# Performance work log

Measured on AMD Instinct MI355X. Metric: run time of the kernel, lower is better.

Reference implementation:

```python
"""Hybrid decoder trunk: DEPTH layers, each one pre-RMSNorm mixer sub-layer with four
parallel head groups (Hymba-style) that read the same normalised input through ONE
combined input projection and are merged by concatenation into ONE output projection.
  group A: Conformer convolution module (GLU -> causal depthwise conv k=31 -> LayerNorm -> swish -> pointwise)
  group B: S5 complex-diagonal MIMO state space (16 groups x 16 channels, 64 complex states per group)
  group C: LFM2-style short gated convolution  B * conv3(C * x)
  group D: gated DeltaNet (short conv on q/k/v, per-head decay, chunked WY form)
Every group output is multiplied by its own SiLU gate path (Mamba-block widening).
Input x: (BATCH, SEQ, D_MODEL) float32. Output: (BATCH, SEQ, D_MODEL).
"""
import math
import jax, jax.numpy as jnp
from jax import lax

D_MODEL = 1024
BATCH = 4
SEQ = 4096
DEPTH = 4

MIX_WIDTH = D_MODEL
BRANCH = MIX_WIDTH // 4
CONF_KERNEL = 31
S5_GROUP = 16
S5_GROUPS = BRANCH // S5_GROUP
S5_STATE = 64
SC_KERNEL = 3
DN_HEADS = 4
DN_HEAD_DIM = BRANCH // DN_HEADS
DN_CONV = 4
DN_CHUNK = 64
NORM_EPS = 1e-6
IN_WIDTHS = (BRANCH, BRANCH, BRANCH,
             BRANCH, BRANCH,
             BRANCH, BRANCH, BRANCH, BRANCH,
             BRANCH, BRANCH, BRANCH, DN_HEADS, DN_HEADS, BRANCH)
IN_COLS = 13 * BRANCH + 2 * DN_HEADS


def rms_norm(x, g):
    x32 = x.astype(jnp.float32)
    y = x32 * lax.rsqrt(jnp.mean(x32 * x32, axis=-1, keepdims=True) + NORM_EPS)
    return (y * g.astype(jnp.float32)).astype(x.dtype)


def layer_norm(x, g, b):
    x32 = x.astype(jnp.float32)
    mu = jnp.mean(x32, axis=-1, keepdims=True)
    xc = x32 - mu
    y = xc * lax.rsqrt(jnp.mean(xc * xc, axis=-1, keepdims=True) + NORM_EPS)
    return (y * g.astype(jnp.float32) + b.astype(jnp.float32)).astype(x.dtype)


def l2_normalize(x):
    return x * lax.rsqrt(jnp.sum(x * x, axis=-1, keepdims=True) + NORM_EPS)


def causal_depthwise_conv(x, w):
    K, C = w.shape
    return lax.conv_general_dilated(
        x, w[:, None, :], window_strides=(1,), padding=[(K - 1, 0)],
        dimension_numbers=("NWC", "WIO", "NWC"), feature_group_count=C)


def split_columns(p):
    outs, start = [], 0
    for w in IN_WIDTHS:
        outs.append(p[..., start:start + w])
        start += w
    return outs


def conformer_conv_branch(val, gate, conv_w, conv_b, ln_g, ln_b, pw_w, pw_b):
    a = val * jax.nn.sigmoid(gate)
    a = causal_depthwise_conv(a, conv_w) + conv_b
    a = layer_norm(a, ln_g, ln_b)
    a = jax.nn.silu(a)
    return a @ pw_w + pw_b


def s5_branch(u, lam_re, lam_im, b_re, b_im, c_re, c_im, d_skip, log_dt, glu_w, glu_b):
    bsz, L, _ = u.shape
    f32 = jnp.float32
    u32 = u.astype(f32)
    lam = lax.complex(jnp.minimum(lam_re.astype(f32), -1e-4), lam_im.astype(f32))
    dt = jnp.exp(log_dt.astype(f32))[:, None]
    lam_bar = jnp.exp(lam * dt)
    b = lax.complex(b_re.astype(f32), b_im.astype(f32))
    b_bar = ((lam_bar - 1.0) / lam)[..., None] * b
    ug = u32.reshape(bsz, L, S5_GROUPS, S5_GROUP).astype(jnp.complex64)
    bu = jnp.einsum("blgh,gph->blgp", ug, b_bar)
    a = jnp.broadcast_to(lam_bar, bu.shape)

    def combine(e1, e2):
        a1, s1 = e1
        a2, s2 = e2
        return a1 * a2, a2 * s1 + s2

    _, states = lax.associative_scan(combine, (a, bu), axis=1)
    c = lax.complex(c_re.astype(f32), c_im.astype(f32))
    y = jnp.real(jnp.einsum("blgp,ghp->blgh", states, c)).reshape(bsz, L, BRANCH)
    y = y + d_skip.astype(f32) * u32
    y = jax.nn.gelu(y).astype(u.dtype)
    return y * jax.nn.sigmoid(y @ glu_w + glu_b)


def short_conv_branch(bg, cg, xc, conv_w):
    return bg * causal_depthwise_conv(cg * xc, conv_w)


def gated_delta_rule_chunked(q, k, v, beta, g):
    bsz, L, H, dk = q.shape
    dv = v.shape[-1]
    C = DN_CHUNK
    N = L // C

    def chunk(t):
        t = t.reshape(bsz, N, C, H, t.shape[-1])
        return jnp.transpose(t, (1, 0, 3, 2, 4))

    q, k, v = chunk(q), chunk(k), chunk(v)
    beta = chunk(beta[..., None])[..., 0]
    g = chunk(g[..., None])[..., 0]
    gc = jnp.cumsum(g, axis=-1)
    idx = jnp.arange(C)
    causal = idx[:, None] >= idx[None, :]
    strict = idx[:, None] > idx[None, :]
    decay = jnp.exp(jnp.where(causal, gc[..., :, None] - gc[..., None, :], -jnp.inf))
    k_beta = k * beta[..., None]
    lmat = jnp.where(strict, jnp.einsum("nbhid,nbhjd->nbhij", k_beta, k) * decay, 0.0)
    rhs = jnp.concatenate([v * beta[..., None], k_beta * jnp.exp(gc)[..., None]], axis=-1)
    sol = lax.linalg.triangular_solve(lmat + jnp.eye(C, dtype=lmat.dtype), rhs,
                                      left_side=True, lower=True)
    u, w = sol[..., :dv], sol[..., dv:]
    attn = jnp.einsum("nbhid,nbhjd->nbhij", q, k) * decay
    q_dec = q * jnp.exp(gc)[..., None]
    g_last = gc[..., -1]
    k_dec = k * jnp.exp(g_last[..., None] - gc)[..., None]

    def step(S, inp):
        attn_c, u_c, w_c, qd, kd, gl = inp
        v_new = u_c - jnp.einsum("bhik,bhkv->bhiv", w_c, S)
        o = jnp.einsum("bhik,bhkv->bhiv", qd, S) + jnp.einsum("bhij,bhjv->bhiv", attn_c, v_new)
        S = S * jnp.exp(gl)[..., None, None] + jnp.einsum("bhik,bhiv->bhkv", kd, v_new)
        return S, o

    S0 = jnp.zeros((bsz, H, dk, dv), jnp.float32)
    _, o = lax.scan(step, S0, (attn, u, w, q_dec, k_dec, g_last))
    return jnp.transpose(o, (1, 0, 3, 2, 4)).reshape(bsz, L, H, dv)


def deltanet_branch(q, k, v, alpha, beta_logit, conv_w, a_log, dt_bias, norm_g):
    bsz, L, _ = q.shape
    f32 = jnp.float32
    qkv = jax.nn.silu(causal_depthwise_conv(jnp.concatenate([q, k, v], axis=-1), conv_w))
    q, k, v = qkv[..., :BRANCH], qkv[..., BRANCH:2 * BRANCH], qkv[..., 2 * BRANCH:]
    q = q.astype(f32).reshape(bsz, L, DN_HEADS, DN_HEAD_DIM)
    k = k.astype(f32).reshape(bsz, L, DN_HEADS, DN_HEAD_DIM)
    v = v.astype(f32).reshape(bsz, L, DN_HEADS, DN_HEAD_DIM)
    q = l2_normalize(q) * (DN_HEAD_DIM ** -0.5)
    k = l2_normalize(k)
    beta = jax.nn.sigmoid(beta_logit.astype(f32))
    g = -jnp.exp(a_log.astype(f32)) * jax.nn.softplus(alpha.astype(f32) + dt_bias.astype(f32))
    o = gated_delta_rule_chunked(q, k, v, beta, g)
    o = rms_norm(o, norm_g)
    return o.reshape(bsz, L, BRANCH)


def setup_inputs(seed: int = 0) -> dict:
    key = jax.random.key(seed)
    ks = jax.random.split(key, 32)
    f32 = jnp.float32

    def nrm(k, shape, s):
        return jax.random.normal(k, shape, f32) * s

    G, P, H = S5_GROUPS, S5_STATE, S5_GROUP
    x = nrm(ks[0], (BATCH, SEQ, D_MODEL), 1.0)
    norm_g = 1.0 + nrm(ks[1], (DEPTH, D_MODEL), 0.02)
    w_in = nrm(ks[2], (DEPTH, D_MODEL, IN_COLS), D_MODEL ** -0.5)
    a_conv_w = nrm(ks[3], (DEPTH, CONF_KERNEL, BRANCH), CONF_KERNEL ** -0.5)
    a_conv_b = nrm(ks[4], (DEPTH, BRANCH), 0.02)
    a_ln_g = 1.0 + nrm(ks[5], (DEPTH, BRANCH), 0.02)
    a_ln_b = nrm(ks[6], (DEPTH, BRANCH), 0.02)
    a_pw_w = nrm(ks[7], (DEPTH, BRANCH, BRANCH), BRANCH ** -0.5)
    a_pw_b = nrm(ks[8], (DEPTH, BRANCH), 0.02)
    n_idx = jnp.arange(P, dtype=f32)
    s5_lambda_re = -0.5 + nrm(ks[9], (DEPTH, G, P), 0.01)
    s5_lambda_im = math.pi * n_idx + nrm(ks[10], (DEPTH, G, P), 0.01)
    s5_b_re = nrm(ks[11], (DEPTH, G, P, H), (2.0 * H) ** -0.5)
    s5_b_im = nrm(ks[12], (DEPTH, G, P, H), (2.0 * H) ** -0.5)
    s5_c_re = nrm(ks[13], (DEPTH, G, H, P), (2.0 * P) ** -0.5)
    s5_c_im = nrm(ks[14], (DEPTH, G, H, P), (2.0 * P) ** -0.5)
    s5_d = nrm(ks[15], (DEPTH, BRANCH), 0.5)
    s5_log_dt = jax.random.uniform(ks[16], (DEPTH, G), f32, math.log(1e-3), math.log(1e-1))
    s5_glu_w = nrm(ks[17], (DEPTH, BRANCH, BRANCH), BRANCH ** -0.5)
    s5_glu_b = nrm(ks[18], (DEPTH, BRANCH), 0.02)
    c_conv_w = nrm(ks[19], (DEPTH, SC_KERNEL, BRANCH), SC_KERNEL ** -0.5)
    d_conv_w = nrm(ks[20], (DEPTH, DN_CONV, 3 * BRANCH), DN_CONV ** -0.5)
    d_a_log = jnp.log(jax.random.uniform(ks[21], (DEPTH, DN_HEADS), f32, 1.0, 16.0))
    dt0 = jnp.exp(jax.random.uniform(ks[22], (DEPTH, DN_HEADS), f32, math.log(1e-3), math.log(1e-1)))
    d_dt_bias = dt0 + jnp.log(-jnp.expm1(-dt0))
    d_norm_g = 1.0 + nrm(ks[23], (DEPTH, DN_HEAD_DIM), 0.02)
    w_out = nrm(ks[24], (DEPTH, MIX_WIDTH, D_MODEL), MIX_WIDTH ** -0.5)
    final_g = 1.0 + nrm(ks[25], (D_MODEL,), 0.02)
    return {"x": x, "norm_g": norm_g, "w_in": w_in,
            "a_conv_w": a_conv_w, "a_conv_b": a_conv_b, "a_ln_g": a_ln_g, "a_ln_b": a_ln_b,
            "a_pw_w": a_pw_w, "a_pw_b": a_pw_b,
            "s5_lambda_re": s5_lambda_re, "s5_lambda_im": s5_lambda_im,
            "s5_b_re": s5_b_re, "s5_b_im": s5_b_im, "s5_c_re": s5_c_re, "s5_c_im": s5_c_im,
            "s5_d": s5_d, "s5_log_dt": s5_log_dt, "s5_glu_w": s5_glu_w, "s5_glu_b": s5_glu_b,
            "c_conv_w": c_conv_w,
            "d_conv_w": d_conv_w, "d_a_log": d_a_log, "d_dt_bias": d_dt_bias, "d_norm_g": d_norm_g,
            "w_out": w_out, "final_g": final_g}


def reference(x, norm_g, w_in, a_conv_w, a_conv_b, a_ln_g, a_ln_b, a_pw_w, a_pw_b,
              s5_lambda_re, s5_lambda_im, s5_b_re, s5_b_im, s5_c_re, s5_c_im,
              s5_d, s5_log_dt, s5_glu_w, s5_glu_b, c_conv_w,
              d_conv_w, d_a_log, d_dt_bias, d_norm_g, w_out, final_g):
    for l in range(DEPTH):
        h = rms_norm(x, norm_g[l])
        proj = h @ w_in[l]
        (a_val, a_gate, a_z, b_u, b_z, c_b, c_c, c_x, c_z,
         d_q, d_k, d_v, d_alpha, d_beta, d_z) = split_columns(proj)
        ya = conformer_conv_branch(a_val, a_gate, a_conv_w[l], a_conv_b[l], a_ln_g[l],
                                   a_ln_b[l], a_pw_w[l], a_pw_b[l]) * jax.nn.silu(a_z)
        yb = s5_branch(b_u, s5_lambda_re[l], s5_lambda_im[l], s5_b_re[l], s5_b_im[l],
                       s5_c_re[l], s5_c_im[l], s5_d[l], s5_log_dt[l],
                       s5_glu_w[l], s5_glu_b[l]) * jax.nn.silu(b_z)
        yc = short_conv_branch(c_b, c_c, c_x, c_conv_w[l]) * jax.nn.silu(c_z)
        yd = deltanet_branch(d_q, d_k, d_v, d_alpha, d_beta, d_conv_w[l], d_a_log[l],
                             d_dt_bias[l], d_norm_g[l]).astype(x.dtype) * jax.nn.silu(d_z)
        mixed = jnp.concatenate([ya, yb.astype(x.dtype), yc, yd], axis=-1)
        x = x + mixed @ w_out[l]
    return rms_norm(x, final_g)
```

## Files before the change

kernel.hip:

```cpp
#include <hip/hip_runtime.h>
#include <cstdio>
#include <cstdint>
namespace pg8 {
#define PG8_LAS __attribute__((address_space(3)))
typedef unsigned short bf16_t;
typedef short bf16x8 __attribute__((ext_vector_type(8)));
typedef float f32x4 __attribute__((ext_vector_type(4)));
typedef unsigned u32x4 __attribute__((ext_vector_type(4)));
constexpr int BM = 256, BK = 64, HALF = 128, HTB = HALF * BK * 2  , STAGE_BYTES = 8 * HTB, NXCD = 8, WGM = 8;

__host__ __device__ __forceinline__ int lds_byte(int r, int c) { const int st = (r >> 4) * 2 + (c >> 5), rr = r & 15, cc = c & 31, ob = rr * 64 + cc * 2; return st * 1024 + (ob ^ (((ob >> 9) & 1) << 5)); }
__host__ __device__ __forceinline__ void stage_rc(int b, int& R, int& C) { const int st = b / 1024, sb = b % 1024, swz = sb ^ (((sb >> 9) & 1) << 5); R = (st >> 1) * 16 + swz / 64; C = (st & 1) * 32 + (swz % 64) / 2; }
__host__ __device__ __forceinline__ int perm32(int rho) { const int n = rho >> 4, i = rho & 15; return 8 * (i >> 2) + 4 * n + (i & 3); }

struct Unit { int pm, pn; };
struct Gemm { const bf16_t* A; const bf16_t* Bt; int M, N, K; };

struct StaticOrder {
    int nM, nN, nwg, G, c;
    __host__ __device__ void init(int M, int N, int G_, int c_) { nM = M / BM; nN = N / BM; nwg = nM * nN; G = G_; c = c_; }
    __host__ __device__ bool next(int i, Unit& u) const {
        const long L = (long)i * G + c; if (L >= nwg) return false;
        int wgid = (int)L; { const int q = nwg / NXCD, r = nwg % NXCD, xcd = wgid % NXCD, off = wgid / NXCD; wgid = (xcd < r ? xcd * (q + 1) : r * (q + 1) + (xcd - r) * q) + off; }
        const int nig = WGM * nN, gid = wgid / nig, fm = gid * WGM, gsz = (nM - fm) < WGM ? (nM - fm) : WGM;
        u.pm = fm + ((wgid % nig) % gsz); u.pn = (wgid % nig) / gsz; return true;
    }
    __device__ __forceinline__ void a_ready(const Unit&) const {}
    __device__ __forceinline__ void done(const Unit&) const {}
};

__device__ __forceinline__ unsigned cvt_pk_bf16(float lo, float hi) { unsigned r; asm volatile("v_cvt_pk_bf16_f32 %0, %1, %2" : "=v"(r) : "v"(lo), "v"(hi)); return r; }
typedef unsigned u32x2 __attribute__((ext_vector_type(2)));

struct EpiInProj {
    static constexpr bool PERM = true, AFTER_DRAIN = false;
    bf16_t* P; const float* part; int cofs;
    __device__ __forceinline__ void operator()(const f32x4 (&acc)[2][2][4][2], const Unit& u, int wr, int wc, int fr, int fq) const {
        const int row0 = u.pm * BM + wr * 64 + fr;
        const int col0 = cofs + u.pn * BM + wc * 32 + 8 * fq;
#pragma unroll
        for (int ai = 0; ai < 2; ++ai)
#pragma unroll
            for (int m = 0; m < 4; ++m) {
                const int row = row0 + ai * HALF + m * 16;
                const f32x4* pp = (const f32x4*)(part + (size_t)row * 16);
                const f32x4 p0 = pp[0], p1 = pp[1], p2 = pp[2], p3 = pp[3];
                const float ss = ((p0[0] + p0[1]) + (p0[2] + p0[3])) + ((p1[0] + p1[1]) + (p1[2] + p1[3])) + ((p2[0] + p2[1]) + (p2[2] + p2[3])) + ((p3[0] + p3[1]) + (p3[2] + p3[3]));
                const float rstd = __builtin_amdgcn_rsqf(ss * (1.0f / 1024.0f) + 1e-6f);
                {
                    bf16_t* rowp = P + (size_t)row * 3328 + col0;
#pragma unroll
                    for (int bj = 0; bj < 2; ++bj) { const f32x4 v0 = acc[ai][bj][m][0] * rstd, v1 = acc[ai][bj][m][1] * rstd;
                        u32x4 w; w.x = cvt_pk_bf16(v0[0], v0[1]); w.y = cvt_pk_bf16(v0[2], v0[3]); w.z = cvt_pk_bf16(v1[0], v1[1]); w.w = cvt_pk_bf16(v1[2], v1[3]);
                        *(u32x4*)(rowp + bj * HALF) = w; }
                }
            }
    }
};

struct EpiOutProj {
    static constexpr bool PERM = false, AFTER_DRAIN = false;
    bf16_t* xb; bf16_t* xb2; float* part; int last;
    __device__ __forceinline__ void operator()(const f32x4 (&acc)[2][2][4][2], const Unit& u, int wr, int wc, int fr, int fq) const {
        const int row0 = u.pm * BM + wr * 64 + fr, col0 = u.pn * BM + wc * 32 + 4 * fq;
#pragma unroll
        for (int ai = 0; ai < 2; ++ai)
#pragma unroll
            for (int m = 0; m < 4; ++m) {
                const int row = row0 + ai * HALF + m * 16;
                float ss = 0.f;
#pragma unroll
                for (int bj = 0; bj < 2; ++bj)
#pragma unroll
                    for (int n = 0; n < 2; ++n) {
                        const size_t off = (size_t)row * 1024 + col0 + bj * HALF + n * 16;
                        const u32x2 xo = *(const u32x2*)(xb + off);
                        f32x4 v = acc[ai][bj][m][n];
                        v[0] += __builtin_bit_cast(float, xo.x << 16); v[1] += __builtin_bit_cast(float, xo.x & 0xffff0000u);
                        v[2] += __builtin_bit_cast(float, xo.y << 16); v[3] += __builtin_bit_cast(float, xo.y & 0xffff0000u);
                        ss += (v[0] * v[0] + v[1] * v[1]) + (v[2] * v[2] + v[3] * v[3]);
                        { u32x2 w; w.x = cvt_pk_bf16(v[0], v[1]); w.y = cvt_pk_bf16(v[2], v[3]); *(u32x2*)((last ? xb2 : xb) + off) = w; }
                    }
                ss += __shfl_xor(ss, 16); ss += __shfl_xor(ss, 32);
                if (fq == 0) part[(size_t)row * 16 + u.pn * 4 + wc] = ss;
            }
    }
};

template <class Epi, class Sched, bool ALIGN_EPI = false, bool SP2 = false>
__device__ __forceinline__ void gemm_phase(PG8_LAS unsigned char* lds, const Gemm g, const Sched& S, const Epi& E, int tid_in) {
    int tid_ = tid_in; asm volatile("" : "+v"(tid_));
    const int tid = tid_, wid = __builtin_amdgcn_readfirstlane(tid >> 6), lane = tid & 63, wr = wid >> 2, wc = wid & 3, fr = lane & 15, fq = lane >> 4;
    const int K = g.K, nt = K / BK;
    unsigned voffA[2], voffB[2];
#pragma unroll
    for (int i = 0; i < 2; ++i) { int R, C; stage_rc(tid * 16 + i * 8192, R, C); const int Rb = Epi::PERM ? ((R & ~31) + perm32(R & 31)) : R;
        voffA[i] = (unsigned)(R * K + C) * 2u; voffB[i] = (unsigned)(Rb * K + C) * 2u; }
    const size_t kstep = (size_t)(BK * 2);
    const size_t hstep = (size_t)HALF * K * 2;
    const size_t tstep = 2 * hstep;
    const unsigned ldsw = (unsigned)wid * 1024u;
    const int aoff = lds_byte(wr * 64 + fr, fq * 8), boff = lds_byte(wc * 32 + fr, fq * 8);
#define PG8_SA(b, h) (((b) * 2 + (h)) * HTB)
#define PG8_SB(b, h) ((4 + (b) * 2 + (h)) * HTB)
#define PG8_STAGE(bufoff, gbase, voff) do { _Pragma("unroll") for (int _i = 0; _i < 2; ++_i) \
        __builtin_amdgcn_global_load_lds((const unsigned*)((const char*)(gbase) + (voff)[_i]), (PG8_LAS unsigned*)(lds + (bufoff) + ldsw + _i * 8192), 16, 0, 0); } while (0)
#define PG8_LDA(dst, b, h) do { _Pragma("unroll") for (int m = 0; m < 4; ++m) _Pragma("unroll") for (int k = 0; k < 2; ++k) dst[m][k] = *(const PG8_LAS bf16x8*)(lds + PG8_SA(b, h) + aoff + m * 2048 + k * 1024); } while (0)
#define PG8_LDB(dst, b, h) do { _Pragma("unroll") for (int n = 0; n < 2; ++n) _Pragma("unroll") for (int k = 0; k < 2; ++k) dst[n][k] = *(const PG8_LAS bf16x8*)(lds + PG8_SB(b, h) + boff + n * 2048 + k * 1024); } while (0)
#define PG8_MMA(ai, bj, At, Bt) do { __builtin_amdgcn_s_setprio(1); _Pragma("unroll") for (int m = 0; m < 4; ++m) _Pragma("unroll") for (int n = 0; n < 2; ++n) _Pragma("unroll") for (int k = 0; k < 2; ++k) \
        acc[ai][bj][m][n] = __builtin_amdgcn_mfma_f32_16x16x32_bf16(Bt[n][k], At[m][k], acc[ai][bj][m][n], 0, 0, 0); __builtin_amdgcn_s_setprio(0); } while (0)
#define PG8_WAIT_V(n) asm volatile("s_waitcnt vmcnt(" #n ")" ::: "memory")
#define PG8_WAIT_L(n) asm volatile("s_waitcnt lgkmcnt(" #n ")" ::: "memory")
#define PG8_BAR __builtin_amdgcn_s_barrier()
#define PG8_SCHED __builtin_amdgcn_sched_barrier(0)
    Unit cur, nxt; int ui = 0;
    if (!S.next(0, cur)) return;
    f32x4 acc[2][2][4][2];
#pragma unroll
    for (int a = 0; a < 2; ++a)
#pragma unroll
        for (int b = 0; b < 2; ++b)
#pragma unroll
            for (int m = 0; m < 4; ++m)
#pragma unroll
                for (int n = 0; n < 2; ++n) acc[a][b][m][n] = (f32x4){0.f, 0.f, 0.f, 0.f};
    bf16x8 At[4][2], B0[2][2], B1[2][2];
    const char* cA = (const char*)g.A + (size_t)cur.pm * tstep; const char* cB = (const char*)g.Bt + (size_t)cur.pn * tstep;
    S.a_ready(cur);
    if constexpr (SP2) {
        PG8_STAGE(PG8_SB(0, 0), cB, voffB); PG8_STAGE(PG8_SB(0, 1), cB + hstep, voffB); PG8_STAGE(PG8_SA(0, 0), cA, voffA); PG8_STAGE(PG8_SA(0, 1), cA + hstep, voffA);
        if (wr == 1) PG8_BAR;
        PG8_WAIT_V(2); PG8_BAR;
        PG8_STAGE(PG8_SB(1, 0), cB + kstep, voffB); PG8_STAGE(PG8_SA(1, 0), cA + kstep, voffA); PG8_STAGE(PG8_SB(1, 1), cB + hstep + kstep, voffB);
        PG8_WAIT_V(6); PG8_BAR;
    } else {
        PG8_STAGE(PG8_SB(0, 0), cB, voffB); PG8_STAGE(PG8_SA(0, 0), cA, voffA); PG8_STAGE(PG8_SB(0, 1), cB + hstep, voffB); PG8_STAGE(PG8_SA(0, 1), cA + hstep, voffA);
        if (wr == 1) PG8_BAR;
        PG8_WAIT_V(4); PG8_BAR;
        PG8_STAGE(PG8_SB(1, 0), cB + kstep, voffB); PG8_STAGE(PG8_SA(1, 0), cA + kstep, voffA); PG8_STAGE(PG8_SB(1, 1), cB + hstep + kstep, voffB);
        PG8_WAIT_V(6); PG8_BAR;
    }
    for (;;) {
        const bool has_next = S.next(ui + 1, nxt);
        const char* nA = has_next ? (const char*)g.A + (size_t)nxt.pm * tstep : cA; const char* nB = has_next ? (const char*)g.Bt + (size_t)nxt.pn * tstep : cB;
        for (int t = 0; t < nt; t += 2) {
            const bool last = (t == nt - 2);
            const char* a1 = cA + (size_t)(t + 1) * kstep;
            const char* a2 = last ? nA : cA + (size_t)(t + 2) * kstep; const char* b2 = last ? nB : cB + (size_t)(t + 2) * kstep;
            const char* a3 = a2 + kstep; const char* b3 = b2 + kstep;
            if (last && has_next) S.a_ready(nxt);
            if constexpr (SP2) {
            PG8_LDB(B0, 0, 0); PG8_LDB(B1, 0, 1); PG8_SCHED; PG8_LDA(At, 0, 0); PG8_STAGE(PG8_SA(1, 1), a1 + hstep, voffA);
            PG8_WAIT_V(8); PG8_WAIT_L(0); PG8_BAR; PG8_MMA(0, 0, At, B0); PG8_MMA(0, 1, At, B1); PG8_BAR; PG8_SCHED;
            PG8_LDA(At, 0, 1); PG8_STAGE(PG8_SB(0, 0), b2, voffB); PG8_STAGE(PG8_SB(0, 1), b2 + hstep, voffB); PG8_STAGE(PG8_SA(0, 0), a2, voffA);
            PG8_WAIT_V(8); PG8_WAIT_L(0); PG8_BAR; PG8_MMA(1, 0, At, B0); PG8_MMA(1, 1, At, B1); PG8_BAR; PG8_SCHED;
            PG8_LDB(B0, 1, 0); PG8_LDB(B1, 1, 1); PG8_SCHED; PG8_LDA(At, 1, 0); PG8_STAGE(PG8_SA(0, 1), a2 + hstep, voffA);
            PG8_WAIT_V(8); PG8_WAIT_L(0); PG8_BAR; PG8_MMA(0, 0, At, B0); PG8_MMA(0, 1, At, B1); PG8_BAR; PG8_SCHED;
            PG8_LDA(At, 1, 1); PG8_STAGE(PG8_SB(1, 0), b3, voffB); PG8_STAGE(PG8_SB(1, 1), b3 + hstep, voffB); PG8_STAGE(PG8_SA(1, 0), a3, voffA);
            PG8_WAIT_V(8); PG8_WAIT_L(0); PG8_BAR; PG8_MMA(1, 0, At, B0); PG8_MMA(1, 1, At, B1); PG8_BAR; PG8_SCHED;
            } else {
            PG8_LDB(B0, 0, 0); PG8_SCHED; PG8_LDA(At, 0, 0); PG8_STAGE(PG8_SA(1, 1), a1 + hstep, voffA);
            PG8_WAIT_L(8); PG8_BAR; PG8_WAIT_L(0); PG8_MMA(0, 0, At, B0); PG8_BAR; PG8_SCHED;
            PG8_LDB(B1, 0, 1); PG8_STAGE(PG8_SB(0, 0), b2, voffB);
            PG8_BAR; PG8_WAIT_L(0); PG8_MMA(0, 1, At, B1); PG8_BAR;
            PG8_LDA(At, 0, 1); PG8_STAGE(PG8_SA(0, 0), a2, voffA);
            PG8_BAR; PG8_WAIT_L(0); PG8_MMA(1, 0, At, B0); PG8_BAR; PG8_SCHED;
            PG8_STAGE(PG8_SB(0, 1), b2 + hstep, voffB);
            PG8_WAIT_V(6); PG8_BAR; PG8_MMA(1, 1, At, B1); PG8_BAR;
            PG8_LDB(B0, 1, 0); PG8_SCHED; PG8_LDA(At, 1, 0); PG8_STAGE(PG8_SA(0, 1), a2 + hstep, voffA);
            PG8_WAIT_L(8); PG8_BAR; PG8_WAIT_L(0); PG8_MMA(0, 0, At, B0); PG8_BAR; PG8_SCHED;
            PG8_LDB(B1, 1, 1); PG8_STAGE(PG8_SB(1, 0), b3, voffB);
            PG8_BAR; PG8_WAIT_L(0); PG8_MMA(0, 1, At, B1); PG8_BAR;
            PG8_LDA(At, 1, 1); PG8_STAGE(PG8_SA(1, 0), a3, voffA);
            PG8_BAR; PG8_WAIT_L(0); PG8_MMA(1, 0, At, B0); PG8_BAR; PG8_SCHED;
            PG8_STAGE(PG8_SB(1, 1), b3 + hstep, voffB);
            PG8_WAIT_V(6); PG8_BAR; PG8_MMA(1, 1, At, B1); PG8_BAR;
            }
        }
        if constexpr (ALIGN_EPI) { if (wr == 0) PG8_BAR; }
        if constexpr (!Epi::AFTER_DRAIN) { E(acc, cur, wr, wc, fr, fq); S.done(cur); }
        if (!has_next) break;
#pragma unroll
        for (int a = 0; a < 2; ++a)
#pragma unroll
            for (int b = 0; b < 2; ++b)
#pragma unroll
                for (int m = 0; m < 4; ++m)
#pragma unroll
                    for (int n = 0; n < 2; ++n) acc[a][b][m][n] = (f32x4){0.f, 0.f, 0.f, 0.f};
        cur = nxt; cA = nA; cB = nB; ++ui;
        if constexpr (ALIGN_EPI) { if (wr == 1) PG8_BAR; }
    }
    PG8_WAIT_V(0);
    if constexpr (!ALIGN_EPI) { if (wr == 0) PG8_BAR; }
    PG8_BAR;
    if constexpr (Epi::AFTER_DRAIN) { E.fused(acc, cur, wr, wc, fr, fq, lds, wid, lane); S.done(cur); }
#undef PG8_SA
#undef PG8_SB
#undef PG8_STAGE
#undef PG8_LDA
#undef PG8_LDB
#undef PG8_MMA
#undef PG8_WAIT_V
#undef PG8_WAIT_L
#undef PG8_BAR
#undef PG8_SCHED
}
}

constexpr int NWAVES = 8;
constexpr int BATCH = 4, SEQ = 4096, DM = 1024, DEPTH = 4, BR = 256;
constexpr int MTOK = BATCH * SEQ;
constexpr int IN_COLS = 3336, NPAD = 3584, PLD = 3328;
constexpr int C_AVAL = 0, C_AGATE = 256, C_AZ = 512, C_BU = 768, C_BZ = 1024, C_CB = 1280, C_CC = 1536, C_CX = 1792, C_CZ = 2048,
              C_DQ = 2304, C_DK = 2560, C_DV = 2816, C_DZ = 3072;

constexpr size_t MiB = 1u << 20;
constexpr size_t WS_CTL = 0, CTL_ZERO_BYTES = 1 * MiB;
constexpr size_t WS_WIN = 2 * MiB;
constexpr size_t WIN_BYTES = (size_t)NPAD * DM * 2;
constexpr size_t WS_WOUT = 30 * MiB;
constexpr size_t WS_SMALL = 38 * MiB;
constexpr size_t WS_S5TAB = 39 * MiB;
constexpr size_t WS_PROJ = 60 * MiB;
constexpr size_t WS_AB = 164 * MiB;
constexpr size_t WS_PART = 165 * MiB;
constexpr size_t WS_MIXED = 166 * MiB;
constexpr size_t WS_XB = 198 * MiB;
constexpr size_t WS_SCR = 198 * MiB;
constexpr size_t WS_MISC = 238 * MiB;
constexpr size_t WS_END = 256 * MiB;

constexpr int CW_BAR = 4096;
constexpr int LDS_BYTES = 147456;
constexpr int RING_BYTES = 131072, LDSCTL_OFF = RING_BYTES, MISC_OFF = LDSCTL_OFF + 320;

#define GAS __attribute__((address_space(1)))
#define LAS __attribute__((address_space(3)))
typedef unsigned short bf16;
typedef unsigned v4u __attribute__((ext_vector_type(4)));
typedef unsigned v2u __attribute__((ext_vector_type(2)));
typedef float f32x4 __attribute__((ext_vector_type(4)));
typedef short bf16x8 __attribute__((ext_vector_type(8)));
#define LDS_WAIT() asm volatile("s_waitcnt lgkmcnt(0)" ::: "memory")
#define VM_WAIT() asm volatile("s_waitcnt vmcnt(0)" ::: "memory")
typedef __bf16 bf16x2h __attribute__((ext_vector_type(2)));
typedef float f32x2h __attribute__((ext_vector_type(2)));
__device__ __forceinline__ unsigned pk2(float lo, float hi) { return __builtin_bit_cast(unsigned, __builtin_convertvector((f32x2h){lo, hi}, bf16x2h)); }
__device__ __forceinline__ unsigned f2bf(float f) { return pk2(f, 0.f) & 0xffffu; }
__device__ __forceinline__ float bf2f(unsigned short u) { return __builtin_bit_cast(float, (unsigned)u << 16); }
__device__ __forceinline__ float bflo(unsigned u) { return __builtin_bit_cast(float, u << 16); }
__device__ __forceinline__ float bfhi(unsigned u) { return __builtin_bit_cast(float, u & 0xffff0000u); }
__device__ __forceinline__ float rcpf_(float x) { return __builtin_amdgcn_rcpf(x); }
__device__ __forceinline__ float rsqf_(float x) { return __builtin_amdgcn_rsqf(x); }
__device__ __forceinline__ float sigmoidf_(float x) { return rcpf_(1.0f + __expf(-x)); }
__device__ __forceinline__ float siluf_(float x) { return x * rcpf_(1.0f + __expf(-x)); }
__device__ __forceinline__ float geluf_(float x) { const float u = 0.7978845608028654f * (x + 0.044715f * x * x * x); return x * rcpf_(1.0f + __expf(-2.0f * u)); }
__device__ __forceinline__ float softplusf_(float x) { return x > 20.f ? x : log1pf(expf(x)); }
__device__ __forceinline__ float wave_sum(float v) {
#pragma unroll
    for (int o = 1; o < 64; o <<= 1) v += __shfl_xor(v, o);
    return v;
}

#define XB_TMO      128
#define XB_XCNT(j)  (256  + 64 * (j))
#define XB_XSUB(j)  (1280 + 64 * (j))
#define XB_XGEN(j)  (2304 + 64 * (j))
#define XB_TOP      3328
#define XB_TOPGEN   3392
#define XCD_BAR_WORDS 3456
#define XB_SPIN_CAP (1u << 24)

__device__ __forceinline__ unsigned xb_ld(unsigned* p)              { return __hip_atomic_load(p, __ATOMIC_RELAXED, __HIP_MEMORY_SCOPE_AGENT); }
__device__ __forceinline__ unsigned xb_add(unsigned* p, unsigned v) { return __hip_atomic_fetch_add(p, v, __ATOMIC_RELAXED, __HIP_MEMORY_SCOPE_AGENT); }
__device__ __forceinline__ unsigned xb_xcc_id() { return (unsigned)__builtin_amdgcn_s_getreg((3 << 11) | 20) & 0xFu; }
#define XB_SPIN(cond, bar) do { unsigned _sp = 0; while (cond) { __builtin_amdgcn_s_sleep(1); \
    if ((++_sp & 255u) == 0u) { if (xb_ld(&(bar)[XB_TMO])) break; if (_sp > XB_SPIN_CAP) { atomicAdd(&(bar)[XB_TMO], 1u); break; } } } } while (0)

struct XcdBarrier {
    unsigned* bar; unsigned x;
    volatile LAS unsigned* st;
};

__device__ __forceinline__ XcdBarrier xcd_barrier_post(unsigned* bar, volatile LAS unsigned* st) {
    XcdBarrier b; b.bar = bar; b.x = xb_xcc_id(); b.st = st;
    if (threadIdx.x == 0) (void)xb_add(&bar[XB_XCNT(b.x)], 1u);
    return b;
}
__device__ __forceinline__ void xcd_barrier_complete(unsigned* bar, unsigned x, unsigned& nloc, unsigned& nx) {
    const unsigned G = gridDim.x * gridDim.y * gridDim.z;
    unsigned sum, cnt, mine, sp = 0u;
    for (;;) {
        sum = 0u; cnt = 0u; mine = 0u;
#pragma unroll
        for (unsigned j = 0; j < 16; ++j) { const unsigned c = xb_ld(&bar[XB_XCNT(j)]); sum += c; cnt += (c > 0u) ? 1u : 0u; mine = (j == x) ? c : mine; }
        if (sum == G) break;
        __builtin_amdgcn_s_sleep(1);
        if ((++sp & 255u) == 0u) { if (xb_ld(&bar[XB_TMO])) break; if (sp > XB_SPIN_CAP) { atomicAdd(&bar[XB_TMO], 1u); break; } }
    }
    nloc = mine > 0u ? mine : 1u; nx = cnt > 0u ? cnt : 1u;
}

__device__ __forceinline__ void xcd_barrier(const XcdBarrier& b) {
    asm volatile("s_waitcnt vmcnt(0)" ::: "memory");
    __syncthreads();
    if (threadIdx.x == 0) {
        unsigned* bar = b.bar;
        __builtin_amdgcn_s_waitcnt(0);
        unsigned nloc = b.st[0], nx = b.st[1];
        if (nloc == 0u) { xcd_barrier_complete(bar, b.x, nloc, nx); b.st[0] = nloc; b.st[1] = nx; }
        const unsigned old = xb_add(&bar[XB_XSUB(b.x)], 1u);
        const unsigned gen = old / nloc;
        if (old + 1u == (gen + 1u) * nloc) {
            __builtin_amdgcn_fence(__ATOMIC_RELEASE, "agent");
            asm volatile("s_waitcnt vmcnt(0)" ::: "memory");
            const unsigned og = xb_add(&bar[XB_TOP], 1u);
            const unsigned tg = og / nx;
            if (og + 1u == (tg + 1u) * nx) xb_add(&bar[XB_TOPGEN], 1u);
            else XB_SPIN(xb_ld(&bar[XB_TOPGEN]) == tg, bar);
            __builtin_amdgcn_fence(__ATOMIC_ACQUIRE, "agent");
            xb_add(&bar[XB_XGEN(b.x)], 1u);
            asm volatile("s_waitcnt vmcnt(0)" ::: "memory");
        } else {
            XB_SPIN(xb_ld(&bar[XB_XGEN(b.x)]) == gen, bar);
            __builtin_amdgcn_fence(__ATOMIC_ACQUIRE, "agent");
            asm volatile("s_waitcnt vmcnt(0)" ::: "memory");
        }
    }
    __syncthreads();
}


struct Args { const float* in[26]; float* out; unsigned char* ws; int ph_lo, ph_hi, layer, pad; };
enum { I_X = 0, I_NORMG, I_WIN, I_ACW, I_ACB, I_ALG, I_ALB, I_APW, I_APB, I_LRE, I_LIM, I_BRE, I_BIM, I_CRE, I_CIM, I_S5D, I_LOGDT, I_GLUW, I_GLUB,
       I_CCW, I_DCW, I_ALOG, I_DTB, I_DNG, I_WOUT, I_FING };

__device__ __forceinline__ const float* inptr(int i) {
    typedef const float* cfp;
    const __attribute__((address_space(4))) cfp* base = (const __attribute__((address_space(4))) cfp*)__builtin_amdgcn_kernarg_segment_ptr();
    asm volatile("" : "+s"(i));
    return (const float*)(const GAS float*)base[i];
}
__device__ __forceinline__ int win_dest(int n) { return n < 3072 ? n : (n < 3080 ? n + 256 : n - 8); }
__device__ __forceinline__ void p0_transpose_item(const float* W, int K, int N, bf16* WT, LAS float* scr, int item, int lane, const float* gs, bool perm) {
    const int nblk = (N + 31) / 32, kb = item / nblk, nb = item % nblk, k0 = 64 * kb, n0 = 32 * nb;
    float tv[32];
#pragma unroll
    for (int i = 0; i < 32; ++i) { const int kk = 2 * i + (lane >> 5); const int n = n0 + (lane & 31);
        tv[i] = (n < N) ? W[(size_t)(k0 + kk) * N + n] : 0.f; }
    const float g0 = gs ? gs[k0 + (lane >> 5) + 2 * (lane & 31)] : 1.f;
#pragma unroll
    for (int i = 0; i < 32; ++i) { const int kk = 2 * i + (lane >> 5);
        const float g = __shfl(g0, i + (lane & 32));
        scr[kk * 33 + (lane & 31)] = tv[i] * g; }
    LDS_WAIT(); asm volatile("" ::: "memory");
    const int c = lane & 7;
#pragma unroll
    for (int j = 0; j < 4; ++j) { const int nl = (lane >> 3) + 8 * j; const int n = n0 + nl; const LAS float* s = scr + (8 * c) * 33 + nl;
        v4u o; o.x = pk2(s[0 * 33], s[1 * 33]); o.y = pk2(s[2 * 33], s[3 * 33]); o.z = pk2(s[4 * 33], s[5 * 33]); o.w = pk2(s[6 * 33], s[7 * 33]);
        if (n < N) { const int dn = perm ? win_dest(n) : n; *(GAS v4u*)(WT + (size_t)dn * K + k0 + 8 * c) = o; } }
    LDS_WAIT(); asm volatile("" ::: "memory");
}

__device__ __forceinline__ void phase_prologue(const Args& a, unsigned char* ws, LAS unsigned char* lds, int gw, int NGW, int wave, int lane) {
    LAS float* scr = (LAS float*)(lds + wave * 16384);
    constexpr int I_WIN_L = (DM / 64) * ((IN_COLS + 31) / 32);
    constexpr int I_WOUT_L = (DM / 64) * (DM / 32);
    constexpr int I_SM_L = (BR / 64) * (BR / 32);
    constexpr int PER_L = I_WIN_L + I_WOUT_L + 2 * I_SM_L;
    for (int rnd = 0; ; ++rnd) {
        const int it = gw + rnd * NGW; if (it >= DEPTH * PER_L) break;
        const int l = it / PER_L; int r = it % PER_L;
        if (r < I_WIN_L) { p0_transpose_item(inptr(I_WIN) + (size_t)l * DM * IN_COLS, DM, IN_COLS, (bf16*)(ws + WS_WIN + l * WIN_BYTES), scr, r, lane, inptr(I_NORMG) + l * DM, true); continue; } r -= I_WIN_L;
        if (r < I_WOUT_L) { p0_transpose_item(inptr(I_WOUT) + (size_t)l * DM * DM, DM, DM, (bf16*)(ws + WS_WOUT + (size_t)l * 2 * MiB), scr, r, lane, nullptr, false); continue; } r -= I_WOUT_L;
        if (r < I_SM_L) { p0_transpose_item(inptr(I_APW) + (size_t)l * BR * BR, BR, BR, (bf16*)(ws + WS_SMALL + (size_t)l * 262144), scr, r, lane, nullptr, false); continue; } r -= I_SM_L;
        p0_transpose_item(inptr(I_GLUW) + (size_t)l * BR * BR, BR, BR, (bf16*)(ws + WS_SMALL + (size_t)l * 262144 + 131072), scr, r, lane, nullptr, false);
    }
    for (int it = gw; it < DEPTH * (NPAD - IN_COLS); it += NGW) {
        const int l = it / (NPAD - IN_COLS), r = IN_COLS + it % (NPAD - IN_COLS);
        GAS v4u* p = (GAS v4u*)(ws + WS_WIN + l * WIN_BYTES + (size_t)r * DM * 2);
        p[lane] = (v4u){0u, 0u, 0u, 0u}; p[lane + 64] = (v4u){0u, 0u, 0u, 0u};
    }
    const float* x = inptr(I_X); bf16* xb = (bf16*)a.out; float* part = (float*)(ws + WS_PART);
    for (int m = gw; m < MTOK; m += NGW) {
        const GAS f32x4* xr = (const GAS f32x4*)(x + (size_t)m * DM) + lane;
        f32x4 v[4]; float s = 0.f;
#pragma unroll
        for (int j = 0; j < 4; ++j) { v[j] = xr[64 * j]; s += (v[j][0] * v[j][0] + v[j][1] * v[j][1]) + (v[j][2] * v[j][2] + v[j][3] * v[j][3]); }
        s = wave_sum(s);
        GAS v2u* o8 = (GAS v2u*)(xb + (size_t)m * DM) + lane;
#pragma unroll
        for (int j = 0; j < 4; ++j) { v2u w; w.x = pk2(v[j][0], v[j][1]); w.y = pk2(v[j][2], v[j][3]); o8[64 * j] = w; }
        if (lane < 16) part[(size_t)m * 16 + lane] = (lane == 0) ? s : 0.f;
    }
}

__device__ __forceinline__ void phase_final_norm(const Args& a, const bf16* xl, int gw, int NGW, int lane) {
    const float* fg = inptr(I_FING);
    f32x4 g[4];
#pragma unroll
    for (int j = 0; j < 4; ++j) g[j] = ((const GAS f32x4*)fg)[lane + 64 * j];
    for (int m = gw; m < MTOK; m += NGW) {
        const GAS v2u* xr = (const GAS v2u*)(xl + (size_t)m * DM) + lane;
        GAS f32x4* orow = (GAS f32x4*)(a.out + (size_t)m * DM) + lane;
        f32x4 v[4]; float s = 0.f;
#pragma unroll
        for (int j = 0; j < 4; ++j) { const v2u w = xr[64 * j]; v[j] = (f32x4){bflo(w.x), bfhi(w.x), bflo(w.y), bfhi(w.y)}; s += (v[j][0] * v[j][0] + v[j][1] * v[j][1]) + (v[j][2] * v[j][2] + v[j][3] * v[j][3]); }
        s = wave_sum(s);
        const float rstd = rsqf_(s * (1.0f / DM) + 1e-6f);
#pragma unroll
        for (int j = 0; j < 4; ++j) orow[64 * j] = v[j] * rstd * g[j];
    }
}


constexpr size_t MISC_SP = 0, MISC_BT = 8 * MiB, MISC_XLOC = 16 * MiB, CTL_EGL = 512 * 1024;
constexpr int DNL_WAVE_LDS = 65024;
#define MFMA16(a, b, c) __builtin_amdgcn_mfma_f32_16x16x32_bf16(a, b, c, 0, 0, 0)
__device__ __forceinline__ v2u pack4(const f32x4 v) { v2u w; w.x = pk2(v[0], v[1]); w.y = pk2(v[2], v[3]); return w; }
__device__ __forceinline__ bf16x8 pack8(const f32x4 a, const f32x4 b) { v4u w; w.x = pk2(a[0], a[1]); w.y = pk2(a[2], a[3]); w.z = pk2(b[0], b[1]); w.w = pk2(b[2], b[3]); return __builtin_bit_cast(bf16x8, w); }
__device__ __forceinline__ void unpack8(const v4u r, float (&x)[8]) { x[0] = bflo(r.x); x[1] = bfhi(r.x); x[2] = bflo(r.y); x[3] = bfhi(r.y); x[4] = bflo(r.z); x[5] = bfhi(r.z); x[6] = bflo(r.w); x[7] = bfhi(r.w); }

constexpr size_t S5G_BYTES = 335872;
constexpr int S5_POW = 0, S5_KT = 36864, S5_CC = 69632, S5_BM = 73728;
typedef float f32x2v __attribute__((ext_vector_type(2)));

__device__ __forceinline__ f32x2v cmul_(f32x2v a, f32x2v b) { return (f32x2v){a.x * b.x - a.y * b.y, a.x * b.y + a.y * b.x}; }
__device__ __forceinline__ void s5_tables(unsigned char* ws, LAS unsigned char* lds, int item, int tid) {
    const int lg = item >> 2, q = item & 3;
    unsigned char* tb = ws + WS_S5TAB + (size_t)lg * S5G_BYTES;
    f32x2v* gPOW = (f32x2v*)(tb + S5_POW); bf16* gKT = (bf16*)(tb + S5_KT); bf16* gCC = (bf16*)(tb + S5_CC); bf16* gBM = (bf16*)(tb + S5_BM);
    LAS f32x2v* POWs = (LAS f32x2v*)lds; LAS f32x2v* BBs = (LAS f32x2v*)(lds + 33280); LAS f32x2v* Cs = (LAS f32x2v*)(lds + 41472);
    const float* lre = inptr(I_LRE) + lg * 64; const float* lim = inptr(I_LIM) + lg * 64;
    __syncthreads();
    const float dt = expf(inptr(I_LOGDT)[lg]);
    float lr_[2], li_[2], br_[2], bi_[2], cr_[2], ci_[2];
#pragma unroll
    for (int k = 0; k < 2; ++k) { const int e = tid + 512 * k, p = e >> 4, h = e & 15;
        lr_[k] = fminf(lre[p], -1e-4f); li_[k] = lim[p]; br_[k] = inptr(I_BRE)[(lg * 64 + p) * 16 + h]; bi_[k] = inptr(I_BIM)[(lg * 64 + p) * 16 + h];
        cr_[k] = inptr(I_CRE)[lg * 1024 + e]; ci_[k] = inptr(I_CIM)[lg * 1024 + e]; }
    {
        const int p = tid & 63, j = tid >> 6; const float lr = fminf(lre[p], -1e-4f) * dt, li = lim[p] * dt;
        const float mag = expf(lr); float sn, cs; sincosf(li, &sn, &cs);
        const f32x2v l1 = (f32x2v){mag * cs, mag * sn}, l2 = cmul_(l1, l1), l4 = cmul_(l2, l2), l8 = cmul_(l4, l4);
        f32x2v cur = (f32x2v){1.f, 0.f};
        if (j & 1) cur = cmul_(cur, l1);
        if (j & 2) cur = cmul_(cur, l2);
        if (j & 4) cur = cmul_(cur, l4);
#pragma unroll
        for (int i = 0; i < 9; ++i) {
            const int t = j + 8 * i;
            if (t <= 64) { POWs[t * 64 + p] = cur; if (q == 0) gPOW[t * 64 + p] = cur; }
            cur = cmul_(cur, l8);
        }
    }
#pragma unroll
    for (int k = 0; k < 2; ++k) { const int e = tid + 512 * k; const float lr = lr_[k], li = li_[k];
        const float mag = expf(lr * dt); float sn, cs; sincosf(li * dt, &sn, &cs);
        const float ar = mag * cs - 1.f, ai = mag * sn, den = lr * lr + li * li;
        const float cfr = (ar * lr + ai * li) / den, cfi = (ai * lr - ar * li) / den;
        BBs[e] = (f32x2v){cfr * br_[k] - cfi * bi_[k], cfr * bi_[k] + cfi * br_[k]};
        Cs[e] = (f32x2v){cr_[k], ci_[k]}; }
    __syncthreads();
    {
        const int wv = tid >> 6, ln_ = tid & 15, gq_ = (tid >> 4) & 3;
        bf16x8 bh[4], bl[4];
#pragma unroll
        for (int ks = 0; ks < 4; ++ks) {
            const LAS f32x4* pq = (const LAS f32x4*)(POWs + (16 * q + ln_) * 64 + 16 * ks + 4 * gq_);
            const f32x4 v0 = pq[0], v1 = pq[1];
            v4u hi, lo;
            hi.x = pk2(v0[0], v0[1]); hi.y = pk2(v0[2], v0[3]); hi.z = pk2(v1[0], v1[1]); hi.w = pk2(v1[2], v1[3]);
            lo.x = pk2(v0[0] - bflo(hi.x), v0[1] - bfhi(hi.x)); lo.y = pk2(v0[2] - bflo(hi.y), v0[3] - bfhi(hi.y)); lo.z = pk2(v1[0] - bflo(hi.z), v1[1] - bfhi(hi.z)); lo.w = pk2(v1[2] - bflo(hi.w), v1[3] - bfhi(hi.w));
            bh[ks] = __builtin_bit_cast(bf16x8, hi); bl[ks] = __builtin_bit_cast(bf16x8, lo);
        }
        bf16x8 ah[2][4], al[2][4];
#pragma unroll
        for (int mt2 = 0; mt2 < 2; ++mt2)
#pragma unroll
            for (int ks = 0; ks < 4; ++ks) {
                float x[8];
#pragma unroll
                for (int j = 0; j < 4; ++j) { const int pp = 16 * ks + 4 * gq_ + j; const f32x2v c = Cs[(2 * wv + mt2) * 64 + pp], bb = BBs[pp * 16 + ln_];
                    x[2 * j] = c.x * bb.x - c.y * bb.y; x[2 * j + 1] = -(c.x * bb.y + c.y * bb.x); }
                v4u hi, lo;
                hi.x = pk2(x[0], x[1]); hi.y = pk2(x[2], x[3]); hi.z = pk2(x[4], x[5]); hi.w = pk2(x[6], x[7]);
                lo.x = pk2(x[0] - bflo(hi.x), x[1] - bfhi(hi.x)); lo.y = pk2(x[2] - bflo(hi.y), x[3] - bfhi(hi.y)); lo.z = pk2(x[4] - bflo(hi.z), x[5] - bfhi(hi.z)); lo.w = pk2(x[6] - bflo(hi.w), x[7] - bfhi(hi.w));
                ah[mt2][ks] = __builtin_bit_cast(bf16x8, hi); al[mt2][ks] = __builtin_bit_cast(bf16x8, lo);
            }
        __builtin_amdgcn_sched_barrier(0);
#pragma unroll
        for (int mt2 = 0; mt2 < 2; ++mt2) {
            f32x4 acc = (f32x4){0.f, 0.f, 0.f, 0.f};
#pragma unroll
            for (int ks = 0; ks < 4; ++ks) { acc = MFMA16(al[mt2][ks], bh[ks], acc); acc = MFMA16(ah[mt2][ks], bl[ks], acc); acc = MFMA16(ah[mt2][ks], bh[ks], acc); }
            *(v2u*)(gKT + ((2 * wv + mt2) * 64 + 16 * q + ln_) * 16 + 4 * gq_) = pack4(acc);
        }
        __builtin_amdgcn_sched_barrier(0);
    }
#pragma unroll 2
    for (int k = 0; k < 4; ++k) {
        const int u = tid + 512 * k, cl = u & 31, p = u >> 5, chunk = 32 * q + cl, sx = chunk >> 1, h0 = (chunk & 1) * 8;
        const f32x2v pw = POWs[(63 - sx) * 64 + p];
        float vr[8], vi[8];
#pragma unroll
        for (int e = 0; e < 8; ++e) { const f32x2v bb = BBs[p * 16 + h0 + e]; vr[e] = pw.x * bb.x - pw.y * bb.y; vi[e] = pw.x * bb.y + pw.y * bb.x; }
        v4u w; w.x = pk2(vr[0], vr[1]); w.y = pk2(vr[2], vr[3]); w.z = pk2(vr[4], vr[5]); w.w = pk2(vr[6], vr[7]);
        *(v4u*)(gBM + (size_t)(2 * p) * 1024 + chunk * 8) = w;
        w.x = pk2(vi[0], vi[1]); w.y = pk2(vi[2], vi[3]); w.z = pk2(vi[4], vi[5]); w.w = pk2(vi[6], vi[7]);
        *(v4u*)(gBM + (size_t)(2 * p + 1) * 1024 + chunk * 8) = w;
    }
    if (q == 0) {
        for (int k = 0; k < 4; ++k) {
            const int e = tid + 512 * k, h = e >> 7, k2 = e & 127, p = k2 >> 1, ri = k2 & 1;
            const f32x2v c = Cs[h * 64 + p];
            gCC[e] = (bf16)f2bf(ri ? -c.y : c.x);
        }
    }
}

__device__ __forceinline__ void s5_xloc(int l, unsigned char* ws, int item, int wave, int lane) {
    asm volatile("" : "+v"(lane));
    const int g = item >> 4, cs = item & 15, gq = lane >> 4, ln = lane & 15;
    const bf16* proj = (const bf16*)(ws + WS_PROJ);
    const bf16* gBM = (const bf16*)(ws + WS_S5TAB + (size_t)(l * 16 + g) * S5G_BYTES + S5_BM);
    const bf16* ap = gBM + (size_t)(16 * wave + ln) * 1024 + 8 * gq;
    const bf16* bp = proj + (size_t)((cs * 16 + ln) * 64 + (gq >> 1)) * PLD + C_BU + g * 16 + 8 * (gq & 1);
    f32x4 acc = (f32x4){0.f, 0.f, 0.f, 0.f};
#pragma unroll 8
    for (int ks = 0; ks < 32; ++ks) {
        const bf16x8 a = *(const bf16x8*)(ap + 32 * ks);
        const bf16x8 b = *(const bf16x8*)(bp + (size_t)(2 * ks) * PLD);
        acc = MFMA16(a, b, acc);
    }
    float* xl = (float*)(ws + WS_MISC + MISC_XLOC) + ((size_t)(cs * 16 + ln) * 16 + g) * 128 + 16 * wave + 4 * gq;
    *(f32x4*)xl = acc;
}

__device__ __forceinline__ void s5_scan(int l, unsigned char* ws, int e) {
    const int b = e >> 10, g = (e >> 6) & 15, p = e & 63;
    const f32x2v lc = ((const f32x2v*)(ws + WS_S5TAB + (size_t)(l * 16 + g) * S5G_BYTES + S5_POW))[64 * 64 + p];
    f32x2v* xp = (f32x2v*)((float*)(ws + WS_MISC + MISC_XLOC) + ((size_t)(b * 64) * 16 + g) * 128) + p;
    float xr = 0.f, xi = 0.f;
#pragma unroll 1
    for (int n0 = 0; n0 < 64; n0 += 32) {
        f32x2v v[32];
#pragma unroll
        for (int j = 0; j < 32; ++j) v[j] = xp[(size_t)(n0 + j) * 1024];
#pragma unroll
        for (int j = 0; j < 32; ++j) {
            xp[(size_t)(n0 + j) * 1024] = (f32x2v){xr, xi};
            const float nr = lc.x * xr - lc.y * xi + v[j].x, ni = lc.x * xi + lc.y * xr + v[j].y; xr = nr; xi = ni;
        }
    }
}

constexpr int S5O_YL = 65536, S5O_YLD = 528;
#define S5_LOADB(dst, kp, qb) do { _Pragma("unroll") for (int q_ = 0; q_ < 16; ++q_) dst[q_] = *(const bf16x8*)((kp) + 32 * ((qb) + q_)); } while (0)
#define S5_TOEP(src, ub, qb) do { _Pragma("unroll") for (int q_ = 0; q_ < 8; ++q_) { _Pragma("unroll") for (int mt = 0; mt < 4; ++mt) { if (8 * mt + 7 >= (qb) + q_) { \
        const bf16x8 afr_ = *(const LAS bf16x8*)((ub) + (16 * mt - 2 * ((qb) + q_)) * 32); acc[mt] = MFMA16(afr_, src[q_], acc[mt]); \
        if (mt < 3) acc[mt < 3 ? mt + 1 : 3] = MFMA16(afr_, src[q_ + 8], acc[mt < 3 ? mt + 1 : 3]); } } } } while (0)
__device__ __forceinline__ void s5_state_epi(int l, unsigned char* ws, const unsigned char* tb, const float* xin, const LAS unsigned char* UL, LAS unsigned char* YL, int g, f32x4 (&acc)[4], int gq, int ln) {
    const bf16* gCC = (const bf16*)(tb + S5_CC); const float* gPOW = (const float*)(tb + S5_POW);
    {
        bf16x8 cfr[4]; f32x4 z0[4], z1[4], l0[4], l1[4];
#pragma unroll
        for (int ks = 0; ks < 4; ++ks) {
            cfr[ks] = *(const bf16x8*)(gCC + ln * 128 + 32 * ks + 8 * gq);
            const f32x4 x0 = *(const f32x4*)(xin + 2 * (16 * ks + 4 * gq)), x1 = *(const f32x4*)(xin + 2 * (16 * ks + 4 * gq) + 4);
            const float* pp = gPOW + ((ln + 1) * 64 + 16 * ks + 4 * gq) * 2;
            const f32x4 p0 = *(const f32x4*)pp, p1 = *(const f32x4*)(pp + 4);
            const float* lp = gPOW + (16 * 64 + 16 * ks + 4 * gq) * 2;
            l0[ks] = *(const f32x4*)lp; l1[ks] = *(const f32x4*)(lp + 4);
            z0[ks] = (f32x4){p0[0] * x0[0] - p0[1] * x0[1], p0[0] * x0[1] + p0[1] * x0[0], p0[2] * x0[2] - p0[3] * x0[3], p0[2] * x0[3] + p0[3] * x0[2]};
            z1[ks] = (f32x4){p1[0] * x1[0] - p1[1] * x1[1], p1[0] * x1[1] + p1[1] * x1[0], p1[2] * x1[2] - p1[3] * x1[3], p1[2] * x1[3] + p1[3] * x1[2]};
        }
#pragma unroll
        for (int mt = 0; mt < 4; ++mt) {
#pragma unroll
            for (int ks = 0; ks < 4; ++ks) {
                acc[mt] = MFMA16(pack8(z0[ks], z1[ks]), cfr[ks], acc[mt]);
                if (mt < 3) {
                    const f32x4 a = z0[ks], b2 = z1[ks], la = l0[ks], lb = l1[ks];
                    z0[ks] = (f32x4){la[0] * a[0] - la[1] * a[1], la[0] * a[1] + la[1] * a[0], la[2] * a[2] - la[3] * a[3], la[2] * a[3] + la[3] * a[2]};
                    z1[ks] = (f32x4){lb[0] * b2[0] - lb[1] * b2[1], lb[0] * b2[1] + lb[1] * b2[0], lb[2] * b2[2] - lb[3] * b2[3], lb[2] * b2[3] + lb[3] * b2[2]};
                }
            }
        }
    }
    const float dsk = inptr(I_S5D)[l * 256 + g * 16 + ln];
#pragma unroll
    for (int mt = 0; mt < 4; ++mt)
#pragma unroll
        for (int r = 0; r < 4; ++r) {
            const int t = 16 * mt + 4 * gq + r;
            const float u = bf2f(*(const LAS unsigned short*)(UL + (64 + t) * 32 + ln * 2));
            *(LAS unsigned short*)(YL + t * S5O_YLD + (g * 16 + ln) * 2) = (unsigned short)f2bf(geluf_(acc[mt][r] + dsk * u));
        }
}
__device__ __forceinline__ void s5_out(int l, unsigned char* ws, LAS unsigned char* lds, int ci, int wave, int lane) {
    asm volatile("" : "+v"(lane));
    const int gq = lane >> 4, ln = lane & 15;
    const bf16* proj = (const bf16*)(ws + WS_PROJ); bf16* mixed = (bf16*)(ws + WS_MIXED);
    const size_t tok0 = (size_t)ci * 64;
    LAS unsigned char* UL0 = lds + wave * 8192; LAS unsigned char* UL1 = UL0 + 4096; LAS unsigned char* YL = lds + S5O_YL;
    const int g0 = 2 * wave, g1 = g0 + 1;
    const unsigned char* tb0 = ws + WS_S5TAB + (size_t)(l * 16 + g0) * S5G_BYTES; const unsigned char* tb1 = tb0 + S5G_BYTES;
    const bf16* kp0 = (const bf16*)(tb0 + S5_KT) + (ln * 64 + (gq >> 1)) * 16 + 8 * (gq & 1);
    const bf16* kp1 = (const bf16*)(tb1 + S5_KT) + (ln * 64 + (gq >> 1)) * 16 + 8 * (gq & 1);
    const float* xin0 = (const float*)(ws + WS_MISC + MISC_XLOC) + ((size_t)ci * 16 + g0) * 128;
    bf16x8 bA[16], bB[16];
    S5_LOADB(bA, kp0, 0);
    const bf16* up = proj + (tok0 + lane) * PLD + C_BU + g0 * 16;
    const v4u u00 = *(const v4u*)up, u01 = *(const v4u*)(up + 8), u10 = *(const v4u*)(up + 16), u11 = *(const v4u*)(up + 24);
    __syncthreads();
    const v4u z4 = (v4u){0u, 0u, 0u, 0u};
    *(LAS v4u*)(UL0 + lane * 32) = z4; *(LAS v4u*)(UL0 + lane * 32 + 16) = z4; *(LAS v4u*)(UL1 + lane * 32) = z4; *(LAS v4u*)(UL1 + lane * 32 + 16) = z4;
    *(LAS v4u*)(UL0 + (64 + lane) * 32) = u00; *(LAS v4u*)(UL0 + (64 + lane) * 32 + 16) = u01;
    *(LAS v4u*)(UL1 + (64 + lane) * 32) = u10; *(LAS v4u*)(UL1 + (64 + lane) * 32 + 16) = u11;
    S5_LOADB(bB, kp0, 16);
    LDS_WAIT();
    const LAS unsigned char* ub0 = UL0 + (64 + ln - (gq >> 1)) * 32 + 16 * (gq & 1);
    const LAS unsigned char* ub1 = UL1 + (64 + ln - (gq >> 1)) * 32 + 16 * (gq & 1);
    {
        f32x4 acc[4];
#pragma unroll
        for (int mt = 0; mt < 4; ++mt) acc[mt] = (f32x4){0.f, 0.f, 0.f, 0.f};
        S5_TOEP(bA, ub0, 0);
        S5_LOADB(bA, kp1, 0);
        S5_TOEP(bB, ub0, 16);
        __builtin_amdgcn_sched_barrier(0);
        s5_state_epi(l, ws, tb0, xin0, UL0, YL, g0, acc, gq, ln);
        __builtin_amdgcn_sched_barrier(0);
    }
    {
        f32x4 acc[4];
#pragma unroll
        for (int mt = 0; mt < 4; ++mt) acc[mt] = (f32x4){0.f, 0.f, 0.f, 0.f};
        S5_LOADB(bB, kp1, 16);
        S5_TOEP(bA, ub1, 0);
        S5_TOEP(bB, ub1, 16);
        __builtin_amdgcn_sched_barrier(0);
        s5_state_epi(l, ws, tb1, xin0 + 128, UL1, YL, g1, acc, gq, ln);
        __builtin_amdgcn_sched_barrier(0);
    }
    const bf16* gw = (const bf16*)(ws + WS_SMALL + (size_t)l * 262144 + 131072);
    const float* gb = inptr(I_GLUB) + l * 256;
    bf16x8 afr[8], afr1[8]; v2u zv[2][4];
#pragma unroll
    for (int ks = 0; ks < 8; ++ks) afr[ks] = *(const bf16x8*)(gw + (size_t)(32 * wave + ln) * 256 + 32 * ks + 8 * gq);
#pragma unroll
    for (int nt2 = 0; nt2 < 2; ++nt2)
#pragma unroll
        for (int tt = 0; tt < 4; ++tt) zv[nt2][tt] = *(const v2u*)(proj + (tok0 + 16 * tt + ln) * PLD + C_BZ + 32 * wave + 16 * nt2 + 4 * gq);
    LDS_WAIT(); __syncthreads();
#pragma unroll
    for (int nt2 = 0; nt2 < 2; ++nt2) {
        const int n0 = 32 * wave + 16 * nt2;
        f32x4 acc[4];
#pragma unroll
        for (int tt = 0; tt < 4; ++tt) acc[tt] = (f32x4){0.f, 0.f, 0.f, 0.f};
        if (nt2 == 0) {
#pragma unroll
            for (int ks = 0; ks < 8; ++ks) afr1[ks] = *(const bf16x8*)(gw + (size_t)(32 * wave + 16 + ln) * 256 + 32 * ks + 8 * gq);
        }
#pragma unroll
        for (int ks = 0; ks < 8; ++ks) {
#pragma unroll
            for (int tt = 0; tt < 4; ++tt) {
                const bf16x8 bfr = *(const LAS bf16x8*)(YL + (16 * tt + ln) * S5O_YLD + (32 * ks + 8 * gq) * 2);
                acc[tt] = MFMA16(nt2 ? afr1[ks] : afr[ks], bfr, acc[tt]);
            }
        }
        const f32x4 bias = *(const f32x4*)(gb + n0 + 4 * gq);
#pragma unroll
        for (int tt = 0; tt < 4; ++tt) {
            const int t = 16 * tt + ln; const int nn = n0 + 4 * gq;
            const v2u yv = *(const LAS v2u*)(YL + t * S5O_YLD + nn * 2);
            const v2u z = zv[nt2][tt];
            f32x4 o;
            o[0] = bflo(yv.x) * sigmoidf_(acc[tt][0] + bias[0]) * siluf_(bflo(z.x));
            o[1] = bfhi(yv.x) * sigmoidf_(acc[tt][1] + bias[1]) * siluf_(bfhi(z.x));
            o[2] = bflo(yv.y) * sigmoidf_(acc[tt][2] + bias[2]) * siluf_(bflo(z.y));
            o[3] = bfhi(yv.y) * sigmoidf_(acc[tt][3] + bias[3]) * siluf_(bfhi(z.y));
            *(v2u*)(mixed + (tok0 + t) * DM + 256 + nn) = pack4(o);
        }
    }
}
constexpr int AB_CV = 49152, AB_ACTLD = 528;
__device__ __forceinline__ void a_branch(int l, unsigned char* ws, LAS unsigned char* lds, int ci, int tid) {
    asm volatile("" : "+v"(tid));
    const int lane = tid & 63, wave = tid >> 6, gq = lane >> 4, ln = lane & 15;
    const bf16* proj = (const bf16*)(ws + WS_PROJ); bf16* mixed = (bf16*)(ws + WS_MIXED);
    const size_t tok0 = (size_t)ci * 64; const int n = ci & 63;
    LAS unsigned char* AT = lds; LAS float* CV = (LAS float*)(lds + AB_CV); LAS unsigned char* ACT = lds;
    __syncthreads();
    {
        const int c8 = tid & 31, r0 = tid >> 5;
        v4u rv[6], rg[6];
#pragma unroll
        for (int ps = 0; ps < 6; ++ps) {
            const int rr = r0 + 16 * ps;
            rv[ps] = (v4u){0u, 0u, 0u, 0u}; rg[ps] = (v4u){0u, 0u, 0u, 0u};
            if (rr < 94 && (n > 0 || rr >= 30)) { const bf16* p = proj + (tok0 + rr - 30) * PLD + c8 * 8; rv[ps] = *(const v4u*)(p + C_AVAL); rg[ps] = *(const v4u*)(p + C_AGATE); }
        }
#pragma unroll
        for (int ps = 0; ps < 6; ++ps) {
            const int rr = r0 + 16 * ps;
            if (rr < 94) {
                float v[8], gt[8]; unpack8(rv[ps], v); unpack8(rg[ps], gt);
#pragma unroll
                for (int e = 0; e < 8; ++e) v[e] *= sigmoidf_(gt[e]);
                v4u w; w.x = pk2(v[0], v[1]); w.y = pk2(v[2], v[3]); w.z = pk2(v[4], v[5]); w.w = pk2(v[6], v[7]);
                *(LAS v4u*)(AT + rr * 512 + c8 * 16) = w;
            }
        }
    }
    __syncthreads();
    {
        const int c = tid & 255, th = tid >> 8;
        const float* cw = inptr(I_ACW) + l * 31 * 256 + c;
        float w[31];
#pragma unroll
        for (int k = 0; k < 31; ++k) w[k] = cw[k * 256];
        const float bias = inptr(I_ACB)[l * 256 + c];
        float out[32];
#pragma unroll
        for (int i = 0; i < 32; ++i) out[i] = bias;
#pragma unroll
        for (int rr = 0; rr < 62; ++rr) {
            const float a = bf2f(*(const LAS unsigned short*)(AT + (32 * th + rr) * 512 + c * 2));
#pragma unroll
            for (int i = 0; i < 32; ++i) { const int k = rr - i; if (k >= 0 && k < 31) out[i] += w[k] * a; }
        }
#pragma unroll
        for (int i = 0; i < 32; ++i) CV[(32 * th + i) * 256 + c] = out[i];
    }
    __syncthreads();
    {
        const f32x4 lg = *(const f32x4*)(inptr(I_ALG) + l * 256 + lane * 4), lb = *(const f32x4*)(inptr(I_ALB) + l * 256 + lane * 4);
        f32x4 v[8]; float sm[8];
#pragma unroll
        for (int j = 0; j < 8; ++j) { v[j] = *(const LAS f32x4*)(CV + (wave * 8 + j) * 256 + lane * 4); sm[j] = (v[j][0] + v[j][1]) + (v[j][2] + v[j][3]); }
#pragma unroll
        for (int o = 1; o < 64; o <<= 1)
#pragma unroll
            for (int j = 0; j < 8; ++j) sm[j] += __shfl_xor(sm[j], o);
#pragma unroll
        for (int j = 0; j < 8; ++j) { v[j] = v[j] - sm[j] * (1.f / 256.f); sm[j] = (v[j][0] * v[j][0] + v[j][1] * v[j][1]) + (v[j][2] * v[j][2] + v[j][3] * v[j][3]); }
#pragma unroll
        for (int o = 1; o < 64; o <<= 1)
#pragma unroll
            for (int j = 0; j < 8; ++j) sm[j] += __shfl_xor(sm[j], o);
#pragma unroll
        for (int j = 0; j < 8; ++j) {
            const float rs = rsqf_(sm[j] * (1.f / 256.f) + 1e-6f);
            f32x4 y = v[j] * rs * lg + lb;
            y[0] = siluf_(y[0]); y[1] = siluf_(y[1]); y[2] = siluf_(y[2]); y[3] = siluf_(y[3]);
            *(LAS v2u*)(ACT + (wave * 8 + j) * AB_ACTLD + lane * 8) = pack4(y);
        }
    }
    __syncthreads();
    const bf16* gw = (const bf16*)(ws + WS_SMALL + (size_t)l * 262144);
    const float* gb = inptr(I_APB) + l * 256;
    bf16x8 afr[2][8]; v2u zv[2][4];
#pragma unroll
    for (int nt2 = 0; nt2 < 2; ++nt2) {
#pragma unroll
        for (int ks = 0; ks < 8; ++ks) afr[nt2][ks] = *(const bf16x8*)(gw + (size_t)(32 * wave + 16 * nt2 + ln) * 256 + 32 * ks + 8 * gq);
#pragma unroll
        for (int tt = 0; tt < 4; ++tt) zv[nt2][tt] = *(const v2u*)(proj + (tok0 + 16 * tt + ln) * PLD + C_AZ + 32 * wave + 16 * nt2 + 4 * gq);
    }
#pragma unroll
    for (int nt2 = 0; nt2 < 2; ++nt2) {
        const int n0 = 32 * wave + 16 * nt2;
        f32x4 acc[4];
#pragma unroll
        for (int tt = 0; tt < 4; ++tt) acc[tt] = (f32x4){0.f, 0.f, 0.f, 0.f};
#pragma unroll
        for (int ks = 0; ks < 8; ++ks) {
#pragma unroll
            for (int tt = 0; tt < 4; ++tt) {
                const bf16x8 bfr = *(const LAS bf16x8*)(ACT + (16 * tt + ln) * AB_ACTLD + (32 * ks + 8 * gq) * 2);
                acc[tt] = MFMA16(afr[nt2][ks], bfr, acc[tt]);
            }
        }
        const f32x4 bias = *(const f32x4*)(gb + n0 + 4 * gq);
#pragma unroll
        for (int tt = 0; tt < 4; ++tt) {
            const int t = 16 * tt + ln; const int nn = n0 + 4 * gq;
            const v2u z = zv[nt2][tt];
            f32x4 o;
            o[0] = (acc[tt][0] + bias[0]) * siluf_(bflo(z.x)); o[1] = (acc[tt][1] + bias[1]) * siluf_(bfhi(z.x));
            o[2] = (acc[tt][2] + bias[2]) * siluf_(bflo(z.y)); o[3] = (acc[tt][3] + bias[3]) * siluf_(bfhi(z.y));
            *(v2u*)(mixed + (tok0 + t) * DM + nn) = pack4(o);
        }
    }
}

__device__ __forceinline__ void c_branch4(int l, unsigned char* ws, int bx, int tid, int nthr) {
    const bf16* proj = (const bf16*)(ws + WS_PROJ); bf16* mixed = (bf16*)(ws + WS_MIXED);
    const float* cw = inptr(I_CCW) + l * 768;
#pragma unroll 1
    for (int u = tid; u < 1024; u += nthr) {
        const int ci = bx + 64 * (u >> 8), tb = (u >> 5) & 7, c8 = u & 31;
        const size_t tokb = (size_t)ci * 64 + tb * 8;
        const bool first = ((ci & 63) == 0) && tb == 0;
        const bf16* p = proj + tokb * PLD + c8 * 8;
        v4u ra[10], rb[10], rc[8], rz[8];
#pragma unroll
        for (int r = 0; r < 10; ++r) {
            ra[r] = (v4u){0u, 0u, 0u, 0u}; rb[r] = (v4u){0u, 0u, 0u, 0u};
            if (r >= 2 || !first) { ra[r] = *(const v4u*)(p + (r - 2) * PLD + C_CC); rb[r] = *(const v4u*)(p + (r - 2) * PLD + C_CX); }
        }
#pragma unroll
        for (int r = 0; r < 8; ++r) { rc[r] = *(const v4u*)(p + r * PLD + C_CB); rz[r] = *(const v4u*)(p + r * PLD + C_CZ); }
        float w0[8], w1[8], w2[8];
        { const f32x4 a0 = *(const f32x4*)(cw + c8 * 8), a1 = *(const f32x4*)(cw + c8 * 8 + 4), b0 = *(const f32x4*)(cw + 256 + c8 * 8), b1 = *(const f32x4*)(cw + 256 + c8 * 8 + 4),
                      c0 = *(const f32x4*)(cw + 512 + c8 * 8), c1 = *(const f32x4*)(cw + 512 + c8 * 8 + 4);
#pragma unroll
          for (int e = 0; e < 4; ++e) { w0[e] = a0[e]; w0[4 + e] = a1[e]; w1[e] = b0[e]; w1[4 + e] = b1[e]; w2[e] = c0[e]; w2[4 + e] = c1[e]; } }
        float pm2[8], pm1[8], a[8], b[8];
        unpack8(ra[0], a); unpack8(rb[0], b);
#pragma unroll
        for (int e = 0; e < 8; ++e) pm2[e] = a[e] * b[e];
        unpack8(ra[1], a); unpack8(rb[1], b);
#pragma unroll
        for (int e = 0; e < 8; ++e) pm1[e] = a[e] * b[e];
#pragma unroll
        for (int r = 0; r < 8; ++r) {
            float p0[8], acc[8];
            unpack8(ra[r + 2], a); unpack8(rb[r + 2], b);
#pragma unroll
            for (int e = 0; e < 8; ++e) { p0[e] = a[e] * b[e]; acc[e] = w2[e] * p0[e] + w1[e] * pm1[e] + w0[e] * pm2[e]; }
            unpack8(rc[r], a); unpack8(rz[r], b);
            v4u w;
            w.x = pk2(a[0] * acc[0] * siluf_(b[0]), a[1] * acc[1] * siluf_(b[1])); w.y = pk2(a[2] * acc[2] * siluf_(b[2]), a[3] * acc[3] * siluf_(b[3]));
            w.z = pk2(a[4] * acc[4] * siluf_(b[4]), a[5] * acc[5] * siluf_(b[5])); w.w = pk2(a[6] * acc[6] * siluf_(b[6]), a[7] * acc[7] * siluf_(b[7]));
            *(v4u*)(mixed + (tokb + r) * DM + 512 + c8 * 8) = w;
#pragma unroll
            for (int e = 0; e < 8; ++e) { pm2[e] = pm1[e]; pm1[e] = p0[e]; }
        }
    }
}

__device__ __forceinline__ void ab_skinny(unsigned char* ws, const bf16* xb, const bf16* winT, LAS unsigned char* lds, int ci, int tid) {
    asm volatile("" : "+v"(tid));
    const int lane = tid & 63, wave = tid >> 6, gq = lane >> 4, ln = lane & 15;
    const bf16* ap = xb + (size_t)(ci * 64 + ln) * DM + 128 * wave + 8 * gq;
    const bf16* bp = winT + (size_t)(3328 + ln) * DM + 128 * wave + 8 * gq;
    f32x4 acc[4];
#pragma unroll
    for (int mt = 0; mt < 4; ++mt) acc[mt] = (f32x4){0.f, 0.f, 0.f, 0.f};
#pragma unroll
    for (int ks = 0; ks < 4; ++ks) {
        const bf16x8 bfr = *(const bf16x8*)(bp + 32 * ks);
#pragma unroll
        for (int mt = 0; mt < 4; ++mt) acc[mt] = MFMA16(*(const bf16x8*)(ap + (size_t)mt * 16 * DM + 32 * ks), bfr, acc[mt]);
    }
    __syncthreads();
    LAS f32x4* RED = (LAS f32x4*)lds;
#pragma unroll
    for (int mt = 0; mt < 4; ++mt) RED[(wave * 4 + mt) * 64 + lane] = acc[mt];
    __syncthreads();
    {
        const int token = tid >> 3, col = tid & 7, mt = token >> 4, row = token & 15, l2 = (row >> 2) * 16 + col, r = row & 3;
        float s = 0.f;
#pragma unroll
        for (int w = 0; w < 8; ++w) s += ((const LAS float*)(RED + (w * 4 + mt) * 64 + l2))[r];
        const size_t tok = (size_t)ci * 64 + token;
        const f32x4* pp = (const f32x4*)((const float*)(ws + WS_PART) + tok * 16);
        const f32x4 p0 = pp[0], p1 = pp[1], p2 = pp[2], p3 = pp[3];
        const float ss = ((p0[0] + p0[1]) + (p0[2] + p0[3])) + ((p1[0] + p1[1]) + (p1[2] + p1[3])) + ((p2[0] + p2[1]) + (p2[2] + p2[3])) + ((p3[0] + p3[1]) + (p3[2] + p3[3]));
        ((float*)(ws + WS_AB))[tok * 8 + col] = s * rsqf_(ss * (1.0f / 1024.0f) + 1e-6f);
    }
}
constexpr int DL_GATES = 69632, DL_WT = 73728, DL_SS = 76800;
__device__ __forceinline__ v4u pack8s(const float (&y)[8], float s) { v4u w; w.x = pk2(y[0] * s, y[1] * s); w.y = pk2(y[2] * s, y[3] * s); w.z = pk2(y[4] * s, y[5] * s); w.w = pk2(y[6] * s, y[7] * s); return w; }
__device__ __forceinline__ void dl_raw_load(const bf16* proj, int b, int h, int n0, int k, int tid, v4u (&r)[4]) {
    const int n = n0 + k; const size_t tokb = (size_t)b * SEQ + n * 64;
#pragma unroll
    for (int q = 0; q < 4; ++q) {
        const int id = tid + 512 * q;
        r[q] = (v4u){0u, 0u, 0u, 0u};
        if (id < 1608) {
            const int m = id / 536, r2 = id - m * 536, rr = r2 >> 3, c8 = r2 & 7;
            if (n > 0 || rr >= 3) r[q] = *(const v4u*)(proj + (tokb + rr - 3) * PLD + C_DQ + m * 256 + h * 64 + c8 * 8);
        }
    }
}
__device__ __forceinline__ void dl_raw_write(LAS unsigned char* RAW, int buf, int tid, const v4u (&r)[4]) {
#pragma unroll
    for (int q = 0; q < 4; ++q) {
        const int id = tid + 512 * q;
        if (id < 1608) {
            const int m = id / 536, r2 = id - m * 536, rr = r2 >> 3, c8 = r2 & 7;
            *(LAS v4u*)(RAW + buf * 25728 + m * 8576 + rr * 128 + ((c8 ^ (rr & 7)) << 4)) = r[q];
        }
    }
}
__device__ __forceinline__ void dl_conv8l(const LAS unsigned char* R, const LAS float* WTm, int i, int cc, float (&y)[8]) {
    float x0[8], x1[8], x2[8], x3[8];
    { const int r = i + 3; unpack8(*(const LAS v4u*)(R + r * 128 + ((cc ^ (r & 7)) << 4)), x0); }
    { const int r = i + 2; unpack8(*(const LAS v4u*)(R + r * 128 + ((cc ^ (r & 7)) << 4)), x1); }
    { const int r = i + 1; unpack8(*(const LAS v4u*)(R + r * 128 + ((cc ^ (r & 7)) << 4)), x2); }
    { const int r = i;     unpack8(*(const LAS v4u*)(R + r * 128 + ((cc ^ (r & 7)) << 4)), x3); }
#pragma unroll
    for (int hh = 0; hh < 2; ++hh) {
        const f32x4 wa = *(const LAS f32x4*)(WTm + cc * 8 + hh * 4), wb = *(const LAS f32x4*)(WTm + 64 + cc * 8 + hh * 4),
                    wc = *(const LAS f32x4*)(WTm + 128 + cc * 8 + hh * 4), wd = *(const LAS f32x4*)(WTm + 192 + cc * 8 + hh * 4);
#pragma unroll
        for (int e = 0; e < 4; ++e) { const int ee = hh * 4 + e; y[ee] = siluf_(wa[e] * x3[ee] + wb[e] * x2[ee] + wc[e] * x1[ee] + wd[e] * x0[ee]); }
    }
}
__device__ __forceinline__ void dn_local4(int l, unsigned char* ws, LAS unsigned char* lds, int grp, int tid) {
    asm volatile("" : "+v"(tid));
    const int lane = tid & 63, wave = __builtin_amdgcn_readfirstlane(tid >> 6), gq = lane >> 4, ln = lane & 15;
    const int bh = grp >> 4, b = bh >> 2, h = bh & 3, n0 = (grp & 15) * 4;
    const bf16* proj = (const bf16*)(ws + WS_PROJ); const float* ab = (const float*)(ws + WS_AB);
    LAS float* GC = (LAS float*)(lds + DL_GATES); LAS float* BE = GC + 256; LAS float* EG = GC + 512; LAS float* EK = GC + 768;
    LAS float* WT = (LAS float*)(lds + DL_WT); LAS float* SS = (LAS float*)(lds + DL_SS);
    __syncthreads();
    if (wave < 4) {
        const int k = wave; const size_t row = (size_t)b * SEQ + (n0 + k) * 64 + lane;
        const float Adec = expf(inptr(I_ALOG)[l * 4 + h]), dtbias = inptr(I_DTB)[l * 4 + h];
        const float alpha = ab[row * 8 + h], betal = ab[row * 8 + 4 + h];
        float gc = -Adec * softplusf_(alpha + dtbias);
#pragma unroll
        for (int o = 1; o < 64; o <<= 1) { const float t = __builtin_bit_cast(float, __builtin_amdgcn_ds_bpermute((lane - o) << 2, __builtin_bit_cast(int, gc))); if (lane >= o) gc += t; }
        const float glast = __builtin_bit_cast(float, __builtin_amdgcn_readlane(__builtin_bit_cast(int, gc), 63));
        GC[k * 64 + lane] = gc; BE[k * 64 + lane] = sigmoidf_(betal); EG[k * 64 + lane] = expf(gc); EK[k * 64 + lane] = expf(glast - gc);
        if (lane == 0) ((float*)(ws + WS_CTL + CTL_EGL))[bh * 64 + n0 + k] = expf(glast);
    } else if (wave < 7) {
        const int m = wave - 4; const float* cw = inptr(I_DCW) + l * 3072 + m * 256 + h * 64;
#pragma unroll
        for (int tap = 0; tap < 4; ++tap) WT[m * 256 + tap * 64 + lane] = cw[tap * 768 + lane];
    }
    __syncthreads();
    {
        const int cc = wave, i = lane;
        LAS unsigned char* RAW = lds;
        v4u rawr[4];
        dl_raw_load(proj, b, h, n0, 0, tid, rawr); dl_raw_write(RAW, 0, tid, rawr);
#pragma unroll 1
        for (int k = 0; k < 4; ++k) {
            const int n = n0 + k, buf = k & 1;
            unsigned char* scr = ws + WS_SCR + (size_t)(bh * 64 + n) * 40960;
            bf16* gKN = (bf16*)scr; bf16* gQD = (bf16*)(scr + 8192); bf16* gQN = (bf16*)(scr + 16384); bf16* gBKT = (bf16*)(scr + 24576); bf16* gBVT = (bf16*)(scr + 32768);
            bf16* gKDT = (bf16*)(ws + WS_MISC + MISC_BT) + (size_t)(bh * 64 + n) * 4096;
            LDS_WAIT(); __syncthreads();
            if (k + 1 < 4) dl_raw_load(proj, b, h, n0, k + 1, tid, rawr);
            float yq[8], yk[8], yv[8];
            dl_conv8l(RAW + buf * 25728, WT, i, cc, yq); dl_conv8l(RAW + buf * 25728 + 8576, WT + 256, i, cc, yk); dl_conv8l(RAW + buf * 25728 + 17152, WT + 512, i, cc, yv);
            float sq = 0.f, sk = 0.f;
#pragma unroll
            for (int e = 0; e < 8; ++e) { sq += yq[e] * yq[e]; sk += yk[e] * yk[e]; }
            SS[cc * 64 + i] = sq; SS[512 + cc * 64 + i] = sk;
            if (k + 1 < 4) dl_raw_write(RAW, buf ^ 1, tid, rawr);
            LDS_WAIT(); __syncthreads();
            float tq = 0.f, tk = 0.f;
#pragma unroll
            for (int c2 = 0; c2 < 8; ++c2) { tq += SS[c2 * 64 + i]; tk += SS[512 + c2 * 64 + i]; }
            const float scq = 0.125f * rsqf_(tq + 1e-6f), sck = rsqf_(tk + 1e-6f);
            const float be = BE[k * 64 + i], eg = EG[k * 64 + i], ek = EK[k * 64 + i];
            *(v4u*)(gQN + i * 64 + cc * 8) = pack8s(yq, scq);
            *(v4u*)(gQD + i * 64 + cc * 8) = pack8s(yq, scq * eg);
            *(v4u*)(gKN + i * 64 + cc * 8) = pack8s(yk, sck);
            const float sb = sck * be * eg, sd = sck * ek;
#pragma unroll
            for (int e = 0; e < 8; ++e) {
                gBKT[(cc * 8 + e) * 64 + i] = (bf16)f2bf(yk[e] * sb);
                gKDT[(cc * 8 + e) * 64 + i] = (bf16)f2bf(yk[e] * sd);
                gBVT[(cc * 8 + e) * 64 + i] = (bf16)f2bf(yv[e] * be);
            }
        }
    }
    VM_WAIT(); __syncthreads();
    const int k = wave >> 1, role = wave & 1, n = n0 + k;
    unsigned char* scr = ws + WS_SCR + (size_t)(bh * 64 + n) * 40960;
    bf16* gW = (bf16*)scr; bf16* gATT = (bf16*)(scr + 16384); bf16* gMN = (bf16*)(scr + 24576); bf16* gUT = (bf16*)(scr + 32768);
    bf16* gBT = (bf16*)(ws + WS_MISC + MISC_BT) + (size_t)(bh * 64 + n) * 4096;
    LAS float* LM = (LAS float*)(lds + k * 17408); LAS float* TM = LM; LAS unsigned char* GS = lds + k * 17408;
    const LAS float* GCk = GC + k * 64; const LAS float* BEk = BE + k * 64;
    const int foff = (ln * 64 + 8 * gq);
    {
        bf16x8 fk[4][2], fq[4][2];
#pragma unroll
        for (int t = 0; t < 4; ++t)
#pragma unroll
            for (int ks = 0; ks < 2; ++ks) { fk[t][ks] = *(const bf16x8*)(gW + foff + t * 1024 + ks * 32); if (role) fq[t][ks] = *(const bf16x8*)(gATT + foff + t * 1024 + ks * 32); else fq[t][ks] = fk[t][ks]; }
#pragma unroll
        for (int nt = 0; nt < 4; ++nt) {
            const int i = 16 * nt + ln; const float gci = GCk[i], bi = BEk[i];
#pragma unroll
            for (int mt = 0; mt < 4; ++mt) {
                if (mt <= nt) {
                    f32x4 a = (f32x4){0.f, 0.f, 0.f, 0.f};
#pragma unroll
                    for (int ks = 0; ks < 2; ++ks) a = MFMA16(fk[mt][ks], fq[nt][ks], a);
                    const f32x4 gcj = *(const LAS f32x4*)(GCk + 16 * mt + 4 * gq);
                    f32x4 o;
#pragma unroll
                    for (int r = 0; r < 4; ++r) { const int j = 16 * mt + 4 * gq + r; const float dec = (j <= i) ? __expf(gci - gcj[r]) : 0.f;
                        o[r] = role ? a[r] * dec : ((j < i) ? bi * a[r] * dec : 0.f); }
                    if (role) *(v2u*)(gATT + i * 64 + 16 * mt + 4 * gq) = pack4(o);
                    else *(LAS f32x4*)(LM + i * 68 + 16 * mt + 4 * gq) = o;
                } else if (role) {
                    unsigned zz; asm volatile("v_mov_b32 %0, 0" : "=v"(zz));
                    *(v2u*)(gATT + i * 64 + 16 * mt + 4 * gq) = (v2u){zz, zz};
                }
            }
        }
    }
    LDS_WAIT(); __syncthreads();
    if (role == 0) {
        const int c = lane;
#pragma unroll 1
        for (int bi = 0; bi < 4; ++bi) {
            float acc[16];
#pragma unroll
            for (int ii = 0; ii < 16; ++ii) acc[ii] = (16 * bi + ii == c) ? 1.f : 0.f;
#pragma unroll 1
            for (int bj = 0; bj < bi; ++bj) {
                float tj[16];
#pragma unroll
                for (int jj = 0; jj < 16; ++jj) tj[jj] = TM[(16 * bj + jj) * 68 + c];
#pragma unroll
                for (int ii = 0; ii < 16; ++ii) {
                    const LAS f32x4* lp = (const LAS f32x4*)(LM + (16 * bi + ii) * 68 + 16 * bj);
                    const f32x4 l0 = lp[0], l1 = lp[1], l2 = lp[2], l3 = lp[3];
                    float s2 = 0.f;
#pragma unroll
                    for (int e = 0; e < 4; ++e) { s2 += l0[e] * tj[e]; s2 += l1[e] * tj[4 + e]; s2 += l2[e] * tj[8 + e]; s2 += l3[e] * tj[12 + e]; }
                    acc[ii] -= s2;
                }
            }
#pragma unroll
            for (int ii = 1; ii < 16; ++ii) {
                const LAS f32x4* lp = (const LAS f32x4*)(LM + (16 * bi + ii) * 68 + 16 * bi);
                float lrow[16];
#pragma unroll
                for (int q = 0; q < 4; ++q) { if (4 * q < ii) { const f32x4 t = lp[q]; lrow[4 * q] = t[0]; lrow[4 * q + 1] = t[1]; lrow[4 * q + 2] = t[2]; lrow[4 * q + 3] = t[3]; } }
                float s2 = 0.f;
#pragma unroll
                for (int jj = 0; jj + 1 < ii; ++jj) s2 += lrow[jj] * acc[jj];
                acc[ii] = (acc[ii] - s2) - lrow[ii - 1] * acc[ii - 1];
            }
            LDS_WAIT();
#pragma unroll
            for (int ii = 0; ii < 16; ++ii) TM[(16 * bi + ii) * 68 + c] = acc[ii];
            LDS_WAIT();
        }
    } else {
        s5_xloc(l, ws, grp, 2 * k, lane); s5_xloc(l, ws, grp, 2 * k + 1, lane);
    }
    __syncthreads();
    bf16x8 fA_[4][2], fB_[4][2], fv[4][2], fb[4][2];
#pragma unroll
    for (int t = 0; t < 4; ++t)
#pragma unroll
        for (int ks = 0; ks < 2; ++ks) {
            fv[t][ks] = *(const bf16x8*)(gUT + foff + t * 1024 + ks * 32);
            fb[t][ks] = *(const bf16x8*)(gMN + foff + t * 1024 + ks * 32);
            if (role == 0) { const LAS f32x4* tp = (const LAS f32x4*)(TM + (16 * t + ln) * 68 + 32 * ks + 8 * gq); fA_[t][ks] = pack8(tp[0], tp[1]); fB_[t][ks] = fA_[t][ks]; }
            else { fA_[t][ks] = *(const bf16x8*)(gBT + foff + t * 1024 + ks * 32);
                float tv[8];
#pragma unroll
                for (int e = 0; e < 8; ++e) tv[e] = TM[(32 * ks + 8 * gq + e) * 68 + 16 * t + ln];
                v4u w; w.x = pk2(tv[0], tv[1]); w.y = pk2(tv[2], tv[3]); w.z = pk2(tv[4], tv[5]); w.w = pk2(tv[6], tv[7]); fB_[t][ks] = __builtin_bit_cast(bf16x8, w); }
        }
    asm volatile("s_waitcnt vmcnt(0) lgkmcnt(0)" ::: "memory"); __syncthreads();
    if (role == 0) {
#pragma unroll
        for (int nt = 0; nt < 4; ++nt)
#pragma unroll
            for (int mt = 0; mt < 4; ++mt) {
                f32x4 au = (f32x4){0.f, 0.f, 0.f, 0.f}, aw = (f32x4){0.f, 0.f, 0.f, 0.f};
#pragma unroll
                for (int ks = 0; ks < 2; ++ks) { au = MFMA16(fA_[mt][ks], fv[nt][ks], au); aw = MFMA16(fb[nt][ks], fA_[mt][ks], aw); }
                *(v2u*)(gUT + (16 * nt + ln) * 64 + 16 * mt + 4 * gq) = pack4(au);
                *(v2u*)(gW + (16 * mt + ln) * 64 + 16 * nt + 4 * gq) = pack4(aw);
            }
    } else {
        f32x4 ag[4][4];
#pragma unroll
        for (int nt = 0; nt < 4; ++nt)
#pragma unroll
            for (int mt = 0; mt < 4; ++mt) {
                f32x4 a = (f32x4){0.f, 0.f, 0.f, 0.f};
#pragma unroll
                for (int ks = 0; ks < 2; ++ks) a = MFMA16(fA_[mt][ks], fB_[nt][ks], a);
                ag[mt][nt] = a;
            }
#pragma unroll
        for (int mt = 0; mt < 4; ++mt)
#pragma unroll
            for (int nt = 0; nt < 4; ++nt)
#pragma unroll
                for (int r = 0; r < 4; ++r) *(LAS unsigned short*)(GS + (16 * mt + 4 * gq + r) * 144 + (16 * nt + ln) * 2) = (unsigned short)f2bf(ag[mt][nt][r]);
        LDS_WAIT();
        bf16x8 fg[4][2];
#pragma unroll
        for (int t = 0; t < 4; ++t)
#pragma unroll
            for (int ks = 0; ks < 2; ++ks) fg[t][ks] = *(const LAS bf16x8*)(GS + (16 * t + ln) * 144 + (32 * ks + 8 * gq) * 2);
#pragma unroll
        for (int nt = 0; nt < 4; ++nt)
#pragma unroll
            for (int mt = 0; mt < 4; ++mt) {
                f32x4 ab2 = (f32x4){0.f, 0.f, 0.f, 0.f}, am = (f32x4){0.f, 0.f, 0.f, 0.f};
#pragma unroll
                for (int ks = 0; ks < 2; ++ks) { ab2 = MFMA16(fg[mt][ks], fv[nt][ks], ab2); am = MFMA16(fb[nt][ks], fg[mt][ks], am); }
                *(v2u*)(gBT + (16 * nt + ln) * 64 + 16 * mt + 4 * gq) = pack4(ab2);
                *(v2u*)(gMN + (16 * mt + ln) * 64 + 32 * (nt >> 1) + 8 * gq + 4 * (nt & 1)) = pack4(-am);
            }
    }
    LDS_WAIT();
}

__device__ __forceinline__ void dn_chain3(unsigned char* ws, LAS unsigned char* wl, int cidx, int lane) {
    const int bh = cidx >> 2, sv = cidx & 3;
    const int gq = lane >> 4, ln = lane & 15;
    f32x4 S[4];
#pragma unroll
    for (int t = 0; t < 4; ++t) S[t] = (f32x4){0.f, 0.f, 0.f, 0.f};
    const float eglv = ((const float*)(ws + WS_CTL + CTL_EGL))[bh * 64 + lane];
    const unsigned char* mbase = ws + WS_SCR + (size_t)(bh * 64) * 40960 + 24576 + (ln * 64 + 8 * gq) * 2;
    const unsigned char* bbase = ws + WS_MISC + MISC_BT + (size_t)(bh * 64) * 8192 + ((16 * sv + ln) * 64 + 4 * gq) * 2;
    unsigned char* spbase = ws + WS_MISC + MISC_SP + (size_t)(bh * 64) * 8192 + ((16 * sv + ln) * 64 + 4 * gq) * 2;
#pragma unroll
    for (int dt = 0; dt < 4; ++dt) *(v2u*)(spbase + dt * 32) = (v2u){0u, 0u};
    bf16x8 fM[4][4][2]; v2u fB[4][4];
#pragma unroll
    for (int j = 0; j < 4; ++j)
#pragma unroll
        for (int dt = 0; dt < 4; ++dt) {
#pragma unroll
            for (int ks = 0; ks < 2; ++ks) fM[j][dt][ks] = *(const bf16x8*)(mbase + (size_t)j * 40960 + dt * 2048 + ks * 64);
            fB[j][dt] = *(const v2u*)(bbase + (size_t)j * 8192 + dt * 32);
        }
#pragma unroll 1
    for (int n0 = 0; n0 < 64; n0 += 4) {
#pragma unroll
        for (int j = 0; j < 4; ++j) {
            const int n = n0 + j;
            const float eg = __shfl(eglv, n);
            bf16x8 sf[2];
            sf[0] = pack8(S[0], S[1]); sf[1] = pack8(S[2], S[3]);
            f32x4 Sn[4];
#pragma unroll
            for (int dt = 0; dt < 4; ++dt) {
                const v2u bb = fB[j][dt];
                f32x4 a = S[dt] * eg + (f32x4){bflo(bb.x), bfhi(bb.x), bflo(bb.y), bfhi(bb.y)};
#pragma unroll
                for (int ks = 0; ks < 2; ++ks) a = MFMA16(fM[j][dt][ks], sf[ks], a);
                Sn[dt] = a;
            }
#pragma unroll
            for (int dt = 0; dt < 4; ++dt) S[dt] = Sn[dt];
            const int np = (n + 4 < 64) ? n + 4 : 63;
#pragma unroll
            for (int dt = 0; dt < 4; ++dt) {
#pragma unroll
                for (int ks = 0; ks < 2; ++ks) fM[j][dt][ks] = *(const bf16x8*)(mbase + (size_t)np * 40960 + dt * 2048 + ks * 64);
                fB[j][dt] = *(const v2u*)(bbase + (size_t)np * 8192 + dt * 32);
            }
            if (n + 1 < 64) {
#pragma unroll
                for (int dt = 0; dt < 4; ++dt) *(v2u*)(spbase + (size_t)(n + 1) * 8192 + dt * 32) = pack4(S[dt]);
            }
        }
    }
}

__device__ __forceinline__ void dn_out2(int l, unsigned char* ws, LAS unsigned char* VT, LAS float* SSX, int item, int k, int role, int lane) {
    asm volatile("" : "+v"(lane));
    const int b = item >> 8, h = (item >> 6) & 3, n = item & 63;
    const int gq = lane >> 4, ln = lane & 15;
    const bf16* proj = (const bf16*)(ws + WS_PROJ); bf16* mixed = (bf16*)(ws + WS_MIXED);
    const size_t tok0 = (size_t)b * SEQ + n * 64;
    const unsigned char* base = ws + WS_SCR + (size_t)item * 40960;
    const unsigned char* sp = ws + WS_MISC + MISC_SP + (size_t)item * 8192;
    const int foff = (ln * 64 + 8 * gq) * 2;
    bf16x8 fW[4][2], fQ[4][2], fA[4][2];
#pragma unroll
    for (int t = 0; t < 4; ++t)
#pragma unroll
        for (int ks = 0; ks < 2; ++ks) {
            fW[t][ks] = *(const bf16x8*)(base + foff + t * 2048 + ks * 64);
            fQ[t][ks] = *(const bf16x8*)(base + 8192 + foff + t * 2048 + ks * 64);
            fA[t][ks] = *(const bf16x8*)(base + 16384 + foff + t * 2048 + ks * 64);
        }
    bf16x8 sf[2][2]; v2u uu[2][4], zv[2][4];
#pragma unroll
    for (int s2 = 0; s2 < 2; ++s2) {
        const int sv = 2 * role + s2;
#pragma unroll
        for (int ks = 0; ks < 2; ++ks) sf[s2][ks] = *(const bf16x8*)(sp + ((16 * sv + ln) * 64 + 32 * ks + 8 * gq) * 2);
#pragma unroll
        for (int mt = 0; mt < 4; ++mt) {
            uu[s2][mt] = *(const v2u*)(base + 32768 + ((16 * sv + ln) * 64 + 16 * mt + 4 * gq) * 2);
            zv[s2][mt] = *(const v2u*)(proj + (tok0 + 16 * mt + ln) * PLD + C_DZ + h * 64 + 16 * sv + 4 * gq);
        }
    }
    f32x4 o[2][4];
#pragma unroll
    for (int s2 = 0; s2 < 2; ++s2) {
#pragma unroll
        for (int mt = 0; mt < 4; ++mt) {
            f32x4 a = (f32x4){0.f, 0.f, 0.f, 0.f};
#pragma unroll
            for (int ks = 0; ks < 2; ++ks) a = MFMA16(fW[mt][ks], sf[s2][ks], a);
            const v2u u2 = uu[s2][mt];
            const f32x4 vn = (f32x4){bflo(u2.x) - a[0], bfhi(u2.x) - a[1], bflo(u2.y) - a[2], bfhi(u2.y) - a[3]};
            *(LAS v2u*)(VT + ln * 144 + (16 * mt + 4 * gq) * 2) = pack4(vn);
        }
        LDS_WAIT();
        bf16x8 vf[2];
#pragma unroll
        for (int ks = 0; ks < 2; ++ks) vf[ks] = *(const LAS bf16x8*)(VT + ln * 144 + (32 * ks + 8 * gq) * 2);
#pragma unroll
        for (int nt = 0; nt < 4; ++nt) {
            f32x4 a = (f32x4){0.f, 0.f, 0.f, 0.f};
#pragma unroll
            for (int ks = 0; ks < 2; ++ks) a = MFMA16(sf[s2][ks], fQ[nt][ks], a);
#pragma unroll
            for (int ks = 0; ks < 2; ++ks) a = MFMA16(vf[ks], fA[nt][ks], a);
            o[s2][nt] = a;
        }
        LDS_WAIT();
    }
    float ss[4];
#pragma unroll
    for (int nt = 0; nt < 4; ++nt) {
        float t = 0.f;
#pragma unroll
        for (int s2 = 0; s2 < 2; ++s2) t += (o[s2][nt][0] * o[s2][nt][0] + o[s2][nt][1] * o[s2][nt][1]) + (o[s2][nt][2] * o[s2][nt][2] + o[s2][nt][3] * o[s2][nt][3]);
        ss[nt] = t;
    }
#pragma unroll
    for (int nt = 0; nt < 4; ++nt) ss[nt] += __shfl_xor(ss[nt], 16);
#pragma unroll
    for (int nt = 0; nt < 4; ++nt) ss[nt] += __shfl_xor(ss[nt], 32);
    if (gq == 0) {
#pragma unroll
        for (int nt = 0; nt < 4; ++nt) SSX[((k * 2 + role) * 4 + nt) * 16 + ln] = ss[nt];
    }
    LDS_WAIT(); __syncthreads();
    const float* ng = inptr(I_DNG) + l * 64;
#pragma unroll
    for (int nt = 0; nt < 4; ++nt) {
        const float tot = ss[nt] + SSX[((k * 2 + (role ^ 1)) * 4 + nt) * 16 + ln];
        const float rs = rsqf_(tot * (1.f / 64.f) + 1e-6f);
        const size_t row = tok0 + 16 * nt + ln;
#pragma unroll
        for (int s2 = 0; s2 < 2; ++s2) {
            const int v0 = 16 * (2 * role + s2) + 4 * gq;
            const f32x4 g4 = *(const f32x4*)(ng + v0);
            const v2u z = zv[s2][nt];
            f32x4 r;
            r[0] = o[s2][nt][0] * rs * g4[0] * siluf_(bflo(z.x)); r[1] = o[s2][nt][1] * rs * g4[1] * siluf_(bfhi(z.x));
            r[2] = o[s2][nt][2] * rs * g4[2] * siluf_(bflo(z.y)); r[3] = o[s2][nt][3] * rs * g4[3] * siluf_(bfhi(z.y));
            *(v2u*)(mixed + row * DM + 768 + h * 64 + v0) = pack4(r);
        }
    }
}
constexpr int PH_FINAL = 1 + 8 * DEPTH, PH_END = PH_FINAL + 1;
__global__ void __launch_bounds__(NWAVES * 64, 2) mk_kernel(Args args) {
    extern __shared__ __attribute__((aligned(16))) unsigned char lds_raw[];
    LAS unsigned char* lds = (LAS unsigned char*)lds_raw;
    volatile LAS unsigned* MISC = (volatile LAS unsigned*)(lds + MISC_OFF);
    const int tid = threadIdx.x, lane = tid & 63, wave = __builtin_amdgcn_readfirstlane(tid >> 6);
    const int G = gridDim.x; const int bx = blockIdx.x;
    const int vcu = (G % 8 == 0) ? (bx % 8) * (G / 8) + bx / 8 : bx;
    const int gw = vcu * NWAVES + wave, NGW = G * NWAVES;
    unsigned char* ws0 = args.ws;
    for (int u = tid; u < (LDS_BYTES - LDSCTL_OFF) / 4; u += NWAVES * 64) ((LAS unsigned*)(lds + LDSCTL_OFF))[u] = 0u;
    __syncthreads();
    const int lo = args.ph_lo, hi = args.ph_hi;
    XcdBarrier bar; bar.bar = (unsigned*)(ws0 + WS_CTL) + CW_BAR; bar.x = 0; bar.st = nullptr;
    if (hi - lo > 1) bar = xcd_barrier_post((unsigned*)(ws0 + WS_CTL) + CW_BAR, MISC + 8);
    bool need_bar = false;
#define IN(k) (lo <= (k) && (k) < hi)
#define PH_BEGIN(k) if (IN(k)) { if (need_bar) xcd_barrier(bar); need_bar = true;
#define PH_END_ }

    PH_BEGIN(0)
        for (int it = vcu; it < 256; it += G) s5_tables(ws0, lds, it, tid);
        __syncthreads();
        phase_prologue(args, ws0, lds, gw, NGW, wave, lane);
        __syncthreads();
    PH_END_
#pragma nounroll
    for (int l_ = 0; l_ < DEPTH; ++l_) {
        int l = l_; asm volatile("" : "+s"(l));
        unsigned ones_ = ~0u; asm volatile("" : "+s"(ones_));
        int tid2 = wave * 64 + (int)__builtin_amdgcn_mbcnt_hi(ones_, __builtin_amdgcn_mbcnt_lo(ones_, 0u)); asm volatile("" : "+v"(tid2)); const int lane2 = tid2 & 63;
        GAS unsigned char* wsg_ = (GAS unsigned char*)ws0; asm volatile("" : "+s"(wsg_)); unsigned char* ws = (unsigned char*)wsg_;
        GAS float* outg_ = (GAS float*)args.out; asm volatile("" : "+s"(outg_)); float* outp = (float*)outg_;
        const bf16* proj = (const bf16*)(ws + WS_PROJ); bf16* mixed = (bf16*)(ws + WS_MIXED); const float* ab = (const float*)(ws + WS_AB);
        const int pb = 1 + 8 * l;
        PH_BEGIN(pb)
            {
            pg8::Gemm g{(const pg8::bf16_t*)outp, (const pg8::bf16_t*)(ws + WS_WIN + l * WIN_BYTES), MTOK, 3072, DM};
            pg8::StaticOrder S; S.init(MTOK, 3072, G, bx);
            pg8::EpiInProj E{(pg8::bf16_t*)(ws + WS_PROJ), (const float*)(ws + WS_PART), 0};
            pg8::gemm_phase<pg8::EpiInProj, pg8::StaticOrder, true, true>(lds, g, S, E, tid2);
            }
            for (int it = vcu; it < 256; it += G) ab_skinny(ws, (const bf16*)outp, (const bf16*)(ws + WS_WIN + l * WIN_BYTES), lds, it, tid2);
        PH_END_
        PH_BEGIN(pb + 1)
            { for (int it = vcu; it < 256; it += G) dn_local4(l, ws, lds, it, tid2); }
            __syncthreads();
        PH_END_
        PH_BEGIN(pb + 2)
            if (bx < 64) {
                if (wave == 0) dn_chain3(ws, lds, bx, lane2);
                else {
                    c_branch4(l, ws, bx, tid2 - 64, 448);
                    if (bx < 16 && wave <= 4) s5_scan(l, ws, bx * 256 + (tid2 - 64));
                }
            }
            else if (bx < 128) {
                pg8::Gemm g{(const pg8::bf16_t*)outp, (const pg8::bf16_t*)(ws + WS_WIN + l * WIN_BYTES) + (size_t)3072 * DM, MTOK, 256, DM};
                pg8::StaticOrder S; S.init(MTOK, 256, 64, bx - 64);
                pg8::EpiInProj E{(pg8::bf16_t*)(ws + WS_PROJ), (const float*)(ws + WS_PART), 3072};
                pg8::gemm_phase<pg8::EpiInProj, pg8::StaticOrder, true, true>(lds, g, S, E, tid2);
            }
            else {
                int bxl = bx; asm volatile("" : "+s"(bxl));
                for (int it = bxl - 128; it < 256; it += (G - 128)) a_branch(l, ws, lds, it, tid2);
            }
        PH_END_
        PH_BEGIN(pb + 3)
            { for (int it = (wave >> 1) * G + vcu; it < 1024; it += 4 * G) dn_out2(l, ws, lds + 102400 + wave * 2304, (LAS float*)(lds + 122880), it, wave >> 1, wave & 1, lane2); }
            { for (int it = vcu; it < 256; it += G) s5_out(l, ws, lds, it, wave, lane2); }
        PH_END_
        PH_BEGIN(pb + 7)
            pg8::Gemm g{(const pg8::bf16_t*)(ws + WS_MIXED), (const pg8::bf16_t*)(ws + WS_WOUT + (size_t)l * 2 * MiB), MTOK, DM, DM};
            pg8::StaticOrder S; S.init(MTOK, DM, G, bx);
            pg8::EpiOutProj E{(pg8::bf16_t*)outp, (pg8::bf16_t*)(ws + WS_PROJ), (float*)(ws + WS_PART), l == DEPTH - 1};
            pg8::gemm_phase<pg8::EpiOutProj, pg8::StaticOrder, true, true>(lds, g, S, E, tid2);
        PH_END_
    }
    PH_BEGIN(PH_FINAL) { unsigned ones2_ = ~0u; asm volatile("" : "+s"(ones2_)); int tf = wave * 64 + (int)__builtin_amdgcn_mbcnt_hi(ones2_, __builtin_amdgcn_mbcnt_lo(ones2_, 0u)); asm volatile("" : "+v"(tf)); phase_final_norm(args, (const bf16*)(ws0 + WS_PROJ), vcu * NWAVES + (tf >> 6), NGW, tf & 63); } PH_END_
#undef IN
#undef PH_BEGIN
#undef PH_END_
}

extern "C" void kernel_launch(void* const* d_in, const int* in_sizes, int n_in, void* d_out, int out_size, void* d_ws, size_t ws_size, hipStream_t stream) {
    static int grid = 0;
    if (grid == 0) {
        if (n_in != 26 || in_sizes[0] != MTOK * DM || out_size != MTOK * DM || ws_size < WS_END) { fprintf(stderr, "kernel_launch: unexpected shapes (n_in %d, in0 %d, out %d, ws %zu)\n", n_in, n_in > 0 ? in_sizes[0] : -1, out_size, ws_size); grid = -1; return; }
        int dev = 0, cus = 0, per_cu = 0;
        if (hipGetDevice(&dev) != hipSuccess || hipDeviceGetAttribute(&cus, hipDeviceAttributeMultiprocessorCount, dev) != hipSuccess) { grid = -1; return; }
        if (hipFuncSetAttribute((const void*)mk_kernel, hipFuncAttributeMaxDynamicSharedMemorySize, LDS_BYTES) != hipSuccess) { fprintf(stderr, "kernel_launch: hipFuncSetAttribute failed\n"); grid = -1; return; }
        if (hipOccupancyMaxActiveBlocksPerMultiprocessor(&per_cu, (const void*)mk_kernel, NWAVES * 64, LDS_BYTES) != hipSuccess || per_cu < 1) { fprintf(stderr, "kernel_launch: occupancy query says %d blocks per CU\n", per_cu); (void)hipGetLastError(); grid = -1; return; }
        grid = cus;
        if (grid != 256) { fprintf(stderr, "kernel_launch: built for a 256-CU device (got %d)\n", grid); grid = -1; return; }
    }
    if (grid < 0) return;
    (void)hipMemsetAsync((char*)d_ws + WS_CTL, 0, CTL_ZERO_BYTES, stream);
    Args a{};
    for (int i = 0; i < 26; ++i) a.in[i] = (const float*)d_in[i];
    a.out = (float*)d_out; a.ws = (unsigned char*)d_ws;
    a.ph_lo = 0; a.ph_hi = PH_END;
    void* kargs[] = {(void*)&a};
    hipError_t e = hipLaunchCooperativeKernel((const void*)mk_kernel, dim3(grid), dim3(NWAVES * 64), kargs, LDS_BYTES, stream);
    if (e != hipSuccess) fprintf(stderr, "kernel_launch: cooperative launch failed: %s (grid %d)\n", hipGetErrorString(e), grid);
}
```

Measured before the change: 1.434 ms.

## Widen epilogue accesses, restructure S5 output and DeltaNet phases, nontemporal I/O

Bundles many unrelated changes. The in-projection epilogue now reads partial sums per lane and reduces them with shuffles, and the out-projection epilogue switches to a permuted layout with 128-bit residual loads and stores. The rest: a rewritten S5 kernel-table computation (scalar fp32 instead of split-bf16 MFMA), a pipelined two-tile S5 xloc MFMA loop, a wider bT layout for the DeltaNet chain, a wave-level barrier completion in the prologue, LDS flag handshakes replacing __syncthreads in dn_out2, a new split of S5 output work, and nontemporal loads and stores in the prologue and final norm. These aim to cut memory transactions, barrier stalls and latency. The risks are correctness from the layout and sync changes and higher register pressure.

```diff
diff --git a/kernel.hip b/kernel.hip
--- a/kernel.hip
+++ b/kernel.hip
@@ -38,15 +38,22 @@
     __device__ __forceinline__ void operator()(const f32x4 (&acc)[2][2][4][2], const Unit& u, int wr, int wc, int fr, int fq) const {
         const int row0 = u.pm * BM + wr * 64 + fr;
         const int col0 = cofs + u.pn * BM + wc * 32 + 8 * fq;
+        f32x4 pr[2][4]; float rs_[2][4];
+#pragma unroll
+        for (int ai = 0; ai < 2; ++ai)
+#pragma unroll
+            for (int m = 0; m < 4; ++m) pr[ai][m] = *(const f32x4*)(part + (size_t)(row0 + ai * HALF + m * 16) * 16 + 4 * fq);
+#pragma unroll
+        for (int ai = 0; ai < 2; ++ai)
+#pragma unroll
+            for (int m = 0; m < 4; ++m) { float s_ = (pr[ai][m][0] + pr[ai][m][1]) + (pr[ai][m][2] + pr[ai][m][3]); s_ += __shfl_xor(s_, 16); s_ += __shfl_xor(s_, 32);
+                rs_[ai][m] = __builtin_amdgcn_rsqf(s_ * (1.0f / 1024.0f) + 1e-6f); }
 #pragma unroll
         for (int ai = 0; ai < 2; ++ai)
 #pragma unroll
             for (int m = 0; m < 4; ++m) {
                 const int row = row0 + ai * HALF + m * 16;
-                const f32x4* pp = (const f32x4*)(part + (size_t)row * 16);
-                const f32x4 p0 = pp[0], p1 = pp[1], p2 = pp[2], p3 = pp[3];
-                const float ss = ((p0[0] + p0[1]) + (p0[2] + p0[3])) + ((p1[0] + p1[1]) + (p1[2] + p1[3])) + ((p2[0] + p2[1]) + (p2[2] + p2[3])) + ((p3[0] + p3[1]) + (p3[2] + p3[3]));
-                const float rstd = __builtin_amdgcn_rsqf(ss * (1.0f / 1024.0f) + 1e-6f);
+                const float rstd = rs_[ai][m];
                 {
                     bf16_t* rowp = P + (size_t)row * 3328 + col0;
 #pragma unroll
@@ -59,31 +66,37 @@
 };
 
 struct EpiOutProj {
-    static constexpr bool PERM = false, AFTER_DRAIN = false;
+    static constexpr bool PERM = true, AFTER_DRAIN = false;
     bf16_t* xb; bf16_t* xb2; float* part; int last;
     __device__ __forceinline__ void operator()(const f32x4 (&acc)[2][2][4][2], const Unit& u, int wr, int wc, int fr, int fq) const {
-        const int row0 = u.pm * BM + wr * 64 + fr, col0 = u.pn * BM + wc * 32 + 4 * fq;
-#pragma unroll
-        for (int ai = 0; ai < 2; ++ai)
+        const int row0 = u.pm * BM + wr * 64 + fr, col0 = u.pn * BM + wc * 32 + 8 * fq;
+#pragma unroll
+        for (int ai = 0; ai < 2; ++ai) {
+        u32x4 xo[2][4][2];
+#pragma unroll
+            for (int m = 0; m < 4; ++m)
+#pragma unroll
+                for (int bj = 0; bj < 2; ++bj) xo[ai][m][bj] = *(const u32x4*)(xb + (size_t)(row0 + ai * HALF + m * 16) * 1024 + col0 + bj * HALF);
 #pragma unroll
             for (int m = 0; m < 4; ++m) {
                 const int row = row0 + ai * HALF + m * 16;
                 float ss = 0.f;
 #pragma unroll
-                for (int bj = 0; bj < 2; ++bj)
-#pragma unroll
-                    for (int n = 0; n < 2; ++n) {
-                        const size_t off = (size_t)row * 1024 + col0 + bj * HALF + n * 16;
-                        const u32x2 xo = *(const u32x2*)(xb + off);
-                        f32x4 v = acc[ai][bj][m][n];
-                        v[0] += __builtin_bit_cast(float, xo.x << 16); v[1] += __builtin_bit_cast(float, xo.x & 0xffff0000u);
-                        v[2] += __builtin_bit_cast(float, xo.y << 16); v[3] += __builtin_bit_cast(float, xo.y & 0xffff0000u);
-                        ss += (v[0] * v[0] + v[1] * v[1]) + (v[2] * v[2] + v[3] * v[3]);
-                        { u32x2 w; w.x = cvt_pk_bf16(v[0], v[1]); w.y = cvt_pk_bf16(v[2], v[3]); *(u32x2*)((last ? xb2 : xb) + off) = w; }
-                    }
+                for (int bj = 0; bj < 2; ++bj) {
+                    const size_t off = (size_t)row * 1024 + col0 + bj * HALF;
+                    const u32x4 x4 = xo[ai][m][bj];
+                    f32x4 v0 = acc[ai][bj][m][0], v1 = acc[ai][bj][m][1];
+                    v0[0] += __builtin_bit_cast(float, x4.x << 16); v0[1] += __builtin_bit_cast(float, x4.x & 0xffff0000u);
+                    v0[2] += __builtin_bit_cast(float, x4.y << 16); v0[3] += __builtin_bit_cast(float, x4.y & 0xffff0000u);
+                    v1[0] += __builtin_bit_cast(float, x4.z << 16); v1[1] += __builtin_bit_cast(float, x4.z & 0xffff0000u);
+                    v1[2] += __builtin_bit_cast(float, x4.w << 16); v1[3] += __builtin_bit_cast(float, x4.w & 0xffff0000u);
+                    ss += ((v0[0] * v0[0] + v0[1] * v0[1]) + (v0[2] * v0[2] + v0[3] * v0[3])) + ((v1[0] * v1[0] + v1[1] * v1[1]) + (v1[2] * v1[2] + v1[3] * v1[3]));
+                    { u32x4 w; w.x = cvt_pk_bf16(v0[0], v0[1]); w.y = cvt_pk_bf16(v0[2], v0[3]); w.z = cvt_pk_bf16(v1[0], v1[1]); w.w = cvt_pk_bf16(v1[2], v1[3]); *(u32x4*)((last ? xb2 : xb) + off) = w; }
+                }
                 ss += __shfl_xor(ss, 16); ss += __shfl_xor(ss, 32);
                 if (fq == 0) part[(size_t)row * 16 + u.pn * 4 + wc] = ss;
             }
+        }
     }
 };
 
@@ -302,6 +315,27 @@
     nloc = mine > 0u ? mine : 1u; nx = cnt > 0u ? cnt : 1u;
 }
 
+__device__ __forceinline__ void xcd_barrier_complete_wave(unsigned* bar, unsigned x, volatile LAS unsigned* st) {
+    const unsigned G = gridDim.x * gridDim.y * gridDim.z, lane = threadIdx.x & 63u;
+    unsigned c = 0u, cnt = 0u, sp = 0u;
+    for (;;) {
+        c = (lane < 16u) ? xb_ld(&bar[XB_XCNT(lane)]) : 0u;
+        unsigned sum = c; cnt = (c > 0u) ? 1u : 0u;
+#pragma unroll
+        for (int o = 1; o < 16; o <<= 1) { sum += (unsigned)__shfl_xor((int)sum, o); cnt += (unsigned)__shfl_xor((int)cnt, o); }
+        sum = (unsigned)__builtin_amdgcn_readfirstlane((int)sum); cnt = (unsigned)__builtin_amdgcn_readfirstlane((int)cnt);
+        if (sum == G) break;
+        __builtin_amdgcn_s_sleep(1);
+        if ((++sp & 255u) == 0u) {
+            const unsigned tmo = (unsigned)__builtin_amdgcn_readfirstlane((int)xb_ld(&bar[XB_TMO]));
+            if (tmo) break;
+            if (sp > XB_SPIN_CAP) { if (lane == 0u) atomicAdd(&bar[XB_TMO], 1u); break; }
+        }
+    }
+    const unsigned mine = (unsigned)__builtin_amdgcn_readlane((int)c, (int)x);
+    if (lane == 0u) { st[0] = mine > 0u ? mine : 1u; st[1] = cnt > 0u ? cnt : 1u; }
+}
+
 __device__ __forceinline__ void xcd_barrier(const XcdBarrier& b) {
     asm volatile("s_waitcnt vmcnt(0)" ::: "memory");
     __syncthreads();
@@ -345,21 +379,22 @@
 __device__ __forceinline__ int win_dest(int n) { return n < 3072 ? n : (n < 3080 ? n + 256 : n - 8); }
 __device__ __forceinline__ void p0_transpose_item(const float* W, int K, int N, bf16* WT, LAS float* scr, int item, int lane, const float* gs, bool perm) {
     const int nblk = (N + 31) / 32, kb = item / nblk, nb = item % nblk, k0 = 64 * kb, n0 = 32 * nb;
-    float tv[32];
-#pragma unroll
-    for (int i = 0; i < 32; ++i) { const int kk = 2 * i + (lane >> 5); const int n = n0 + (lane & 31);
-        tv[i] = (n < N) ? W[(size_t)(k0 + kk) * N + n] : 0.f; }
-    const float g0 = gs ? gs[k0 + (lane >> 5) + 2 * (lane & 31)] : 1.f;
-#pragma unroll
-    for (int i = 0; i < 32; ++i) { const int kk = 2 * i + (lane >> 5);
-        const float g = __shfl(g0, i + (lane & 32));
-        scr[kk * 33 + (lane & 31)] = tv[i] * g; }
+    typedef float f32x2t __attribute__((ext_vector_type(2)));
+    f32x2t tv[16];
+#pragma unroll
+    for (int i = 0; i < 16; ++i) { const int kk = 4 * i + (lane >> 4); const int n = n0 + 2 * (lane & 15);
+        tv[i] = (n < N) ? __builtin_nontemporal_load((const f32x2t*)&W[(size_t)(k0 + kk) * N + n]) : (f32x2t){0.f, 0.f}; }
+    const float g0 = gs ? gs[k0 + (lane >> 4) + 4 * (lane & 15)] : 1.f;
+#pragma unroll
+    for (int i = 0; i < 16; ++i) { const int kk = 4 * i + (lane >> 4);
+        const float g = __shfl(g0, i + (lane & 48));
+        scr[kk * 33 + 2 * (lane & 15)] = tv[i][0] * g; scr[kk * 33 + 2 * (lane & 15) + 1] = tv[i][1] * g; }
     LDS_WAIT(); asm volatile("" ::: "memory");
     const int c = lane & 7;
 #pragma unroll
     for (int j = 0; j < 4; ++j) { const int nl = (lane >> 3) + 8 * j; const int n = n0 + nl; const LAS float* s = scr + (8 * c) * 33 + nl;
         v4u o; o.x = pk2(s[0 * 33], s[1 * 33]); o.y = pk2(s[2 * 33], s[3 * 33]); o.z = pk2(s[4 * 33], s[5 * 33]); o.w = pk2(s[6 * 33], s[7 * 33]);
-        if (n < N) { const int dn = perm ? win_dest(n) : n; *(GAS v4u*)(WT + (size_t)dn * K + k0 + 8 * c) = o; } }
+        if (n < N) { const int dn = perm ? win_dest(n) : n; __builtin_nontemporal_store(o, (GAS v4u*)(WT + (size_t)dn * K + k0 + 8 * c)); } }
     LDS_WAIT(); asm volatile("" ::: "memory");
 }
 
@@ -387,7 +422,7 @@
         const GAS f32x4* xr = (const GAS f32x4*)(x + (size_t)m * DM) + lane;
         f32x4 v[4]; float s = 0.f;
 #pragma unroll
-        for (int j = 0; j < 4; ++j) { v[j] = xr[64 * j]; s += (v[j][0] * v[j][0] + v[j][1] * v[j][1]) + (v[j][2] * v[j][2] + v[j][3] * v[j][3]); }
+        for (int j = 0; j < 4; ++j) { v[j] = __builtin_nontemporal_load(&xr[64 * j]); s += (v[j][0] * v[j][0] + v[j][1] * v[j][1]) + (v[j][2] * v[j][2] + v[j][3] * v[j][3]); }
         s = wave_sum(s);
         GAS v2u* o8 = (GAS v2u*)(xb + (size_t)m * DM) + lane;
 #pragma unroll
@@ -406,11 +441,11 @@
         GAS f32x4* orow = (GAS f32x4*)(a.out + (size_t)m * DM) + lane;
         f32x4 v[4]; float s = 0.f;
 #pragma unroll
-        for (int j = 0; j < 4; ++j) { const v2u w = xr[64 * j]; v[j] = (f32x4){bflo(w.x), bfhi(w.x), bflo(w.y), bfhi(w.y)}; s += (v[j][0] * v[j][0] + v[j][1] * v[j][1]) + (v[j][2] * v[j][2] + v[j][3] * v[j][3]); }
+        for (int j = 0; j < 4; ++j) { const v2u w = __builtin_nontemporal_load(&xr[64 * j]); v[j] = (f32x4){bflo(w.x), bfhi(w.x), bflo(w.y), bfhi(w.y)}; s += (v[j][0] * v[j][0] + v[j][1] * v[j][1]) + (v[j][2] * v[j][2] + v[j][3] * v[j][3]); }
         s = wave_sum(s);
         const float rstd = rsqf_(s * (1.0f / DM) + 1e-6f);
 #pragma unroll
-        for (int j = 0; j < 4; ++j) orow[64 * j] = v[j] * rstd * g[j];
+        for (int j = 0; j < 4; ++j) __builtin_nontemporal_store(v[j] * rstd * g[j], &orow[64 * j]);
     }
 }
 
@@ -464,40 +499,19 @@
         Cs[e] = (f32x2v){cr_[k], ci_[k]}; }
     __syncthreads();
     {
-        const int wv = tid >> 6, ln_ = tid & 15, gq_ = (tid >> 4) & 3;
-        bf16x8 bh[4], bl[4];
-#pragma unroll
-        for (int ks = 0; ks < 4; ++ks) {
-            const LAS f32x4* pq = (const LAS f32x4*)(POWs + (16 * q + ln_) * 64 + 16 * ks + 4 * gq_);
-            const f32x4 v0 = pq[0], v1 = pq[1];
-            v4u hi, lo;
-            hi.x = pk2(v0[0], v0[1]); hi.y = pk2(v0[2], v0[3]); hi.z = pk2(v1[0], v1[1]); hi.w = pk2(v1[2], v1[3]);
-            lo.x = pk2(v0[0] - bflo(hi.x), v0[1] - bfhi(hi.x)); lo.y = pk2(v0[2] - bflo(hi.y), v0[3] - bfhi(hi.y)); lo.z = pk2(v1[0] - bflo(hi.z), v1[1] - bfhi(hi.z)); lo.w = pk2(v1[2] - bflo(hi.w), v1[3] - bfhi(hi.w));
-            bh[ks] = __builtin_bit_cast(bf16x8, hi); bl[ks] = __builtin_bit_cast(bf16x8, lo);
-        }
-        bf16x8 ah[2][4], al[2][4];
-#pragma unroll
-        for (int mt2 = 0; mt2 < 2; ++mt2)
-#pragma unroll
-            for (int ks = 0; ks < 4; ++ks) {
-                float x[8];
-#pragma unroll
-                for (int j = 0; j < 4; ++j) { const int pp = 16 * ks + 4 * gq_ + j; const f32x2v c = Cs[(2 * wv + mt2) * 64 + pp], bb = BBs[pp * 16 + ln_];
-                    x[2 * j] = c.x * bb.x - c.y * bb.y; x[2 * j + 1] = -(c.x * bb.y + c.y * bb.x); }
-                v4u hi, lo;
-                hi.x = pk2(x[0], x[1]); hi.y = pk2(x[2], x[3]); hi.z = pk2(x[4], x[5]); hi.w = pk2(x[6], x[7]);
-                lo.x = pk2(x[0] - bflo(hi.x), x[1] - bfhi(hi.x)); lo.y = pk2(x[2] - bflo(hi.y), x[3] - bfhi(hi.y)); lo.z = pk2(x[4] - bflo(hi.z), x[5] - bfhi(hi.z)); lo.w = pk2(x[6] - bflo(hi.w), x[7] - bfhi(hi.w));
-                ah[mt2][ks] = __builtin_bit_cast(bf16x8, hi); al[mt2][ks] = __builtin_bit_cast(bf16x8, lo);
-            }
-        __builtin_amdgcn_sched_barrier(0);
-#pragma unroll
-        for (int mt2 = 0; mt2 < 2; ++mt2) {
-            f32x4 acc = (f32x4){0.f, 0.f, 0.f, 0.f};
-#pragma unroll
-            for (int ks = 0; ks < 4; ++ks) { acc = MFMA16(al[mt2][ks], bh[ks], acc); acc = MFMA16(ah[mt2][ks], bl[ks], acc); acc = MFMA16(ah[mt2][ks], bh[ks], acc); }
-            *(v2u*)(gKT + ((2 * wv + mt2) * 64 + 16 * q + ln_) * 16 + 4 * gq_) = pack4(acc);
-        }
-        __builtin_amdgcn_sched_barrier(0);
+        const int pair = tid & 255, h = pair >> 4, hp = pair & 15, half = tid >> 8;
+        float acc[8];
+#pragma unroll
+        for (int j = 0; j < 8; ++j) acc[j] = 0.f;
+#pragma unroll 2
+        for (int p = 0; p < 64; ++p) {
+            const f32x2v c = Cs[h * 64 + p], bb = BBs[p * 16 + hp];
+            const float cmr = c.x * bb.x - c.y * bb.y, cmi = c.x * bb.y + c.y * bb.x;
+#pragma unroll
+            for (int j = 0; j < 8; ++j) { const f32x2v pw = POWs[(16 * q + 8 * half + j) * 64 + p]; acc[j] += cmr * pw.x - cmi * pw.y; }
+        }
+#pragma unroll
+        for (int j = 0; j < 8; ++j) gKT[(h * 64 + 16 * q + 8 * half + j) * 16 + hp] = (bf16)f2bf(acc[j]);
     }
 #pragma unroll 2
     for (int k = 0; k < 4; ++k) {
@@ -507,9 +521,9 @@
 #pragma unroll
         for (int e = 0; e < 8; ++e) { const f32x2v bb = BBs[p * 16 + h0 + e]; vr[e] = pw.x * bb.x - pw.y * bb.y; vi[e] = pw.x * bb.y + pw.y * bb.x; }
         v4u w; w.x = pk2(vr[0], vr[1]); w.y = pk2(vr[2], vr[3]); w.z = pk2(vr[4], vr[5]); w.w = pk2(vr[6], vr[7]);
-        *(v4u*)(gBM + (size_t)(2 * p) * 1024 + chunk * 8) = w;
+        __builtin_nontemporal_store(w, (v4u*)(gBM + (size_t)(2 * p) * 1024 + chunk * 8));
         w.x = pk2(vi[0], vi[1]); w.y = pk2(vi[2], vi[3]); w.z = pk2(vi[4], vi[5]); w.w = pk2(vi[6], vi[7]);
-        *(v4u*)(gBM + (size_t)(2 * p + 1) * 1024 + chunk * 8) = w;
+        __builtin_nontemporal_store(w, (v4u*)(gBM + (size_t)(2 * p + 1) * 1024 + chunk * 8));
     }
     if (q == 0) {
         for (int k = 0; k < 4; ++k) {
@@ -520,22 +534,33 @@
     }
 }
 
-__device__ __forceinline__ void s5_xloc(int l, unsigned char* ws, int item, int wave, int lane) {
+__device__ __forceinline__ void s5_xloc2(int l, unsigned char* ws, int item, int k, int lane) {
     asm volatile("" : "+v"(lane));
     const int g = item >> 4, cs = item & 15, gq = lane >> 4, ln = lane & 15;
     const bf16* proj = (const bf16*)(ws + WS_PROJ);
     const bf16* gBM = (const bf16*)(ws + WS_S5TAB + (size_t)(l * 16 + g) * S5G_BYTES + S5_BM);
-    const bf16* ap = gBM + (size_t)(16 * wave + ln) * 1024 + 8 * gq;
+    const bf16* ap = gBM + (size_t)(32 * k + ln) * 1024 + 8 * gq;
     const bf16* bp = proj + (size_t)((cs * 16 + ln) * 64 + (gq >> 1)) * PLD + C_BU + g * 16 + 8 * (gq & 1);
-    f32x4 acc = (f32x4){0.f, 0.f, 0.f, 0.f};
-#pragma unroll 8
-    for (int ks = 0; ks < 32; ++ks) {
-        const bf16x8 a = *(const bf16x8*)(ap + 32 * ks);
-        const bf16x8 b = *(const bf16x8*)(bp + (size_t)(2 * ks) * PLD);
-        acc = MFMA16(a, b, acc);
-    }
-    float* xl = (float*)(ws + WS_MISC + MISC_XLOC) + ((size_t)(cs * 16 + ln) * 16 + g) * 128 + 16 * wave + 4 * gq;
-    *(f32x4*)xl = acc;
+    f32x4 acc0[2], acc1[2];
+#pragma unroll
+    for (int j = 0; j < 2; ++j) { acc0[j] = (f32x4){0.f, 0.f, 0.f, 0.f}; acc1[j] = (f32x4){0.f, 0.f, 0.f, 0.f}; }
+    bf16x8 A0[3][4], A1[3][4], Bf[3][4];
+#define XL_LOAD(buf, bt) do { _Pragma("unroll") for (int j_ = 0; j_ < 4; ++j_) { const int ks_ = 4 * (bt) + j_; \
+        A0[buf][j_] = *(const bf16x8*)(ap + 32 * ks_); A1[buf][j_] = *(const bf16x8*)(ap + 16 * 1024 + 32 * ks_); Bf[buf][j_] = *(const bf16x8*)(bp + (size_t)(2 * ks_) * PLD); } } while (0)
+    XL_LOAD(0, 0); XL_LOAD(1, 1);
+#pragma unroll
+    for (int bt = 0; bt < 8; ++bt) {
+        __builtin_amdgcn_sched_barrier(0);
+#pragma unroll
+        for (int j = 0; j < 4; ++j) { acc0[j & 1] = MFMA16(A0[bt % 3][j], Bf[bt % 3][j], acc0[j & 1]); acc1[j & 1] = MFMA16(A1[bt % 3][j], Bf[bt % 3][j], acc1[j & 1]); }
+        __builtin_amdgcn_sched_barrier(0);
+        if (bt + 2 < 8) XL_LOAD((bt + 2) % 3, bt + 2);
+        asm volatile("" :: "v"(A0[bt % 3][0]), "v"(A0[bt % 3][1]), "v"(A0[bt % 3][2]), "v"(A0[bt % 3][3]), "v"(A1[bt % 3][0]), "v"(A1[bt % 3][1]), "v"(A1[bt % 3][2]), "v"(A1[bt % 3][3]),
+                              "v"(Bf[bt % 3][0]), "v"(Bf[bt % 3][1]), "v"(Bf[bt % 3][2]), "v"(Bf[bt % 3][3]));
+    }
+#undef XL_LOAD
+    float* xl = (float*)(ws + WS_MISC + MISC_XLOC) + ((size_t)(cs * 16 + ln) * 16 + g) * 128 + 32 * k + 4 * gq;
+    *(f32x4*)xl = acc0[0] + acc0[1]; *(f32x4*)(xl + 16) = acc1[0] + acc1[1];
 }
 
 __device__ __forceinline__ void s5_scan(int l, unsigned char* ws, int e) {
@@ -561,18 +586,23 @@
 #define S5_TOEP(src, ub, qb) do { _Pragma("unroll") for (int q_ = 0; q_ < 8; ++q_) { _Pragma("unroll") for (int mt = 0; mt < 4; ++mt) { if (8 * mt + 7 >= (qb) + q_) { \
         const bf16x8 afr_ = *(const LAS bf16x8*)((ub) + (16 * mt - 2 * ((qb) + q_)) * 32); acc[mt] = MFMA16(afr_, src[q_], acc[mt]); \
         if (mt < 3) acc[mt < 3 ? mt + 1 : 3] = MFMA16(afr_, src[q_ + 8], acc[mt < 3 ? mt + 1 : 3]); } } } } while (0)
-__device__ __forceinline__ void s5_state_epi(int l, unsigned char* ws, const unsigned char* tb, const float* xin, const LAS unsigned char* UL, LAS unsigned char* YL, int g, f32x4 (&acc)[4], int gq, int ln) {
+__device__ __forceinline__ void s5_state_epi(int l, unsigned char* ws, const unsigned char* tb, const f32x4 (&xv)[4][2], const LAS unsigned char* UL, LAS unsigned char* YL, int g, f32x4 (&acc)[4], int gq, int ln) {
     const bf16* gCC = (const bf16*)(tb + S5_CC); const float* gPOW = (const float*)(tb + S5_POW);
     {
-        bf16x8 cfr[4]; f32x4 z0[4], z1[4], l0[4], l1[4];
+        bf16x8 cfr[4]; f32x4 z0[4], z1[4], l0[4], l1[4], pq0[4], pq1[4];
 #pragma unroll
         for (int ks = 0; ks < 4; ++ks) {
             cfr[ks] = *(const bf16x8*)(gCC + ln * 128 + 32 * ks + 8 * gq);
-            const f32x4 x0 = *(const f32x4*)(xin + 2 * (16 * ks + 4 * gq)), x1 = *(const f32x4*)(xin + 2 * (16 * ks + 4 * gq) + 4);
             const float* pp = gPOW + ((ln + 1) * 64 + 16 * ks + 4 * gq) * 2;
-            const f32x4 p0 = *(const f32x4*)pp, p1 = *(const f32x4*)(pp + 4);
+            pq0[ks] = *(const f32x4*)pp; pq1[ks] = *(const f32x4*)(pp + 4);
             const float* lp = gPOW + (16 * 64 + 16 * ks + 4 * gq) * 2;
             l0[ks] = *(const f32x4*)lp; l1[ks] = *(const f32x4*)(lp + 4);
+        }
+        asm volatile("" ::: "memory"); __builtin_amdgcn_sched_barrier(0);
+#pragma unroll
+        for (int ks = 0; ks < 4; ++ks) {
+            const f32x4 x0 = xv[ks][0], x1 = xv[ks][1];
+            const f32x4 p0 = pq0[ks], p1 = pq1[ks];
             z0[ks] = (f32x4){p0[0] * x0[0] - p0[1] * x0[1], p0[0] * x0[1] + p0[1] * x0[0], p0[2] * x0[2] - p0[3] * x0[3], p0[2] * x0[3] + p0[3] * x0[2]};
             z1[ks] = (f32x4){p1[0] * x1[0] - p1[1] * x1[1], p1[0] * x1[1] + p1[1] * x1[0], p1[2] * x1[2] - p1[3] * x1[3], p1[2] * x1[3] + p1[3] * x1[2]};
         }
@@ -599,7 +629,7 @@
             *(LAS unsigned short*)(YL + t * S5O_YLD + (g * 16 + ln) * 2) = (unsigned short)f2bf(geluf_(acc[mt][r] + dsk * u));
         }
 }
-__device__ __forceinline__ void s5_out(int l, unsigned char* ws, LAS unsigned char* lds, int ci, int wave, int lane) {
+__device__ __forceinline__ void s5_groups(int l, unsigned char* ws, LAS unsigned char* lds, int ci, int wave, int lane) {
     asm volatile("" : "+v"(lane));
     const int gq = lane >> 4, ln = lane & 15;
     const bf16* proj = (const bf16*)(ws + WS_PROJ); bf16* mixed = (bf16*)(ws + WS_MIXED);
@@ -612,14 +642,17 @@
     const float* xin0 = (const float*)(ws + WS_MISC + MISC_XLOC) + ((size_t)ci * 16 + g0) * 128;
     bf16x8 bA[16], bB[16];
     S5_LOADB(bA, kp0, 0);
+    f32x4 xv0[4][2], xv1[4][2];
+#pragma unroll
+    for (int ks = 0; ks < 4; ++ks) { xv0[ks][0] = *(const f32x4*)(xin0 + 2 * (16 * ks + 4 * gq)); xv0[ks][1] = *(const f32x4*)(xin0 + 2 * (16 * ks + 4 * gq) + 4); }
     const bf16* up = proj + (tok0 + lane) * PLD + C_BU + g0 * 16;
     const v4u u00 = *(const v4u*)up, u01 = *(const v4u*)(up + 8), u10 = *(const v4u*)(up + 16), u11 = *(const v4u*)(up + 24);
-    __syncthreads();
     const v4u z4 = (v4u){0u, 0u, 0u, 0u};
     *(LAS v4u*)(UL0 + lane * 32) = z4; *(LAS v4u*)(UL0 + lane * 32 + 16) = z4; *(LAS v4u*)(UL1 + lane * 32) = z4; *(LAS v4u*)(UL1 + lane * 32 + 16) = z4;
     *(LAS v4u*)(UL0 + (64 + lane) * 32) = u00; *(LAS v4u*)(UL0 + (64 + lane) * 32 + 16) = u01;
     *(LAS v4u*)(UL1 + (64 + lane) * 32) = u10; *(LAS v4u*)(UL1 + (64 + lane) * 32 + 16) = u11;
     S5_LOADB(bB, kp0, 16);
+    asm volatile("" ::: "memory"); __builtin_amdgcn_sched_barrier(0);
     LDS_WAIT();
     const LAS unsigned char* ub0 = UL0 + (64 + ln - (gq >> 1)) * 32 + 16 * (gq & 1);
     const LAS unsigned char* ub1 = UL1 + (64 + ln - (gq >> 1)) * 32 + 16 * (gq & 1);
@@ -628,10 +661,12 @@
 #pragma unroll
         for (int mt = 0; mt < 4; ++mt) acc[mt] = (f32x4){0.f, 0.f, 0.f, 0.f};
         S5_TOEP(bA, ub0, 0);
+        asm volatile("" ::: "memory"); __builtin_amdgcn_sched_barrier(0);
         S5_LOADB(bA, kp1, 0);
+        asm volatile("" ::: "memory"); __builtin_amdgcn_sched_barrier(0);
         S5_TOEP(bB, ub0, 16);
         __builtin_amdgcn_sched_barrier(0);
-        s5_state_epi(l, ws, tb0, xin0, UL0, YL, g0, acc, gq, ln);
+        s5_state_epi(l, ws, tb0, xv0, UL0, YL, g0, acc, gq, ln);
         __builtin_amdgcn_sched_barrier(0);
     }
     {
@@ -639,15 +674,26 @@
 #pragma unroll
         for (int mt = 0; mt < 4; ++mt) acc[mt] = (f32x4){0.f, 0.f, 0.f, 0.f};
         S5_LOADB(bB, kp1, 16);
+#pragma unroll
+        for (int ks = 0; ks < 4; ++ks) { xv1[ks][0] = *(const f32x4*)(xin0 + 128 + 2 * (16 * ks + 4 * gq)); xv1[ks][1] = *(const f32x4*)(xin0 + 128 + 2 * (16 * ks + 4 * gq) + 4); }
+        asm volatile("" ::: "memory"); __builtin_amdgcn_sched_barrier(0);
         S5_TOEP(bA, ub1, 0);
         S5_TOEP(bB, ub1, 16);
         __builtin_amdgcn_sched_barrier(0);
-        s5_state_epi(l, ws, tb1, xin0 + 128, UL1, YL, g1, acc, gq, ln);
+        s5_state_epi(l, ws, tb1, xv1, UL1, YL, g1, acc, gq, ln);
         __builtin_amdgcn_sched_barrier(0);
     }
+}
+__device__ __forceinline__ void s5_glu(int l, unsigned char* ws, LAS unsigned char* lds, int ci, int wave, int lane) {
+    asm volatile("" : "+v"(lane));
+    const int gq = lane >> 4, ln = lane & 15;
+    const bf16* proj = (const bf16*)(ws + WS_PROJ); bf16* mixed = (bf16*)(ws + WS_MIXED);
+    const size_t tok0 = (size_t)ci * 64;
+    LAS unsigned char* YL = lds + S5O_YL;
     const bf16* gw = (const bf16*)(ws + WS_SMALL + (size_t)l * 262144 + 131072);
     const float* gb = inptr(I_GLUB) + l * 256;
-    bf16x8 afr[8], afr1[8]; v2u zv[2][4];
+    bf16x8 afr[8], afr1[8]; v2u zv[2][4]; f32x4 gbias[2];
+    gbias[0] = *(const f32x4*)(gb + 32 * wave + 4 * gq); gbias[1] = *(const f32x4*)(gb + 32 * wave + 16 + 4 * gq);
 #pragma unroll
     for (int ks = 0; ks < 8; ++ks) afr[ks] = *(const bf16x8*)(gw + (size_t)(32 * wave + ln) * 256 + 32 * ks + 8 * gq);
 #pragma unroll
@@ -673,7 +719,7 @@
                 acc[tt] = MFMA16(nt2 ? afr1[ks] : afr[ks], bfr, acc[tt]);
             }
         }
-        const f32x4 bias = *(const f32x4*)(gb + n0 + 4 * gq);
+        const f32x4 bias = gbias[nt2];
 #pragma unroll
         for (int tt = 0; tt < 4; ++tt) {
             const int t = 16 * tt + ln; const int nn = n0 + 4 * gq;
@@ -689,6 +735,16 @@
     }
 }
 constexpr int AB_CV = 49152, AB_ACTLD = 528;
+__device__ __forceinline__ float dpp_add_(float v, const int ctrl_is_qp1, const int which) {
+    const int x = __builtin_bit_cast(int, v); int t;
+    if (which == 0) t = __builtin_amdgcn_update_dpp(0, x, 0xB1, 0xf, 0xf, true);
+    else if (which == 1) t = __builtin_amdgcn_update_dpp(0, x, 0x4E, 0xf, 0xf, true);
+    else if (which == 2) t = __builtin_amdgcn_update_dpp(0, x, 0x141, 0xf, 0xf, true);
+    else t = __builtin_amdgcn_update_dpp(0, x, 0x140, 0xf, 0xf, true);
+    return v + __builtin_bit_cast(float, t);
+}
+#define LN_REDUCE8(sm) do { _Pragma("unroll") for (int st_ = 0; st_ < 4; ++st_) { _Pragma("unroll") for (int j_ = 0; j_ < 8; ++j_) sm[j_] = dpp_add_(sm[j_], 0, st_); } \
+    _Pragma("unroll") for (int j_ = 0; j_ < 8; ++j_) sm[j_] += __shfl_xor(sm[j_], 16); _Pragma("unroll") for (int j_ = 0; j_ < 8; ++j_) sm[j_] += __shfl_xor(sm[j_], 32); } while (0)
 __device__ __forceinline__ void a_branch(int l, unsigned char* ws, LAS unsigned char* lds, int ci, int tid) {
     asm volatile("" : "+v"(tid));
     const int lane = tid & 63, wave = tid >> 6, gq = lane >> 4, ln = lane & 15;
@@ -721,38 +777,50 @@
     {
         const int c = tid & 255, th = tid >> 8;
         const float* cw = inptr(I_ACW) + l * 31 * 256 + c;
-        float w[31];
-#pragma unroll
-        for (int k = 0; k < 31; ++k) w[k] = cw[k * 256];
+        typedef float f32x2p __attribute__((ext_vector_type(2)));
+        float u[33];
+        u[0] = 0.f; u[32] = 0.f;
+#pragma unroll
+        for (int k = 0; k < 31; ++k) u[31 - k] = cw[k * 256];
         const float bias = inptr(I_ACB)[l * 256 + c];
-        float out[32];
-#pragma unroll
-        for (int i = 0; i < 32; ++i) out[i] = bias;
+        f32x2p o2[16];
+#pragma unroll
+        for (int i = 0; i < 16; ++i) o2[i] = (f32x2p){bias, bias};
 #pragma unroll
         for (int rr = 0; rr < 62; ++rr) {
             const float a = bf2f(*(const LAS unsigned short*)(AT + (32 * th + rr) * 512 + c * 2));
-#pragma unroll
-            for (int i = 0; i < 32; ++i) { const int k = rr - i; if (k >= 0 && k < 31) out[i] += w[k] * a; }
-        }
+            const f32x2p a2 = (f32x2p){a, a};
+#pragma unroll
+            for (int i2 = 0; i2 < 16; ++i2) {
+                const int j = 30 - rr + 2 * i2;
+                if (j >= -1 && j <= 30) o2[i2] = __builtin_elementwise_fma((f32x2p){u[1 + j], u[2 + j]}, a2, o2[i2]);
+            }
+        }
+        float out[32];
+#pragma unroll
+        for (int i = 0; i < 16; ++i) { out[2 * i] = o2[i][0]; out[2 * i + 1] = o2[i][1]; }
 #pragma unroll
         for (int i = 0; i < 32; ++i) CV[(32 * th + i) * 256 + c] = out[i];
     }
     __syncthreads();
+    const float* gb = inptr(I_APB) + l * 256;
+    v2u zv[2][4]; f32x4 pbias[2];
+#pragma unroll
+    for (int nt2 = 0; nt2 < 2; ++nt2) {
+        pbias[nt2] = *(const f32x4*)(gb + 32 * wave + 16 * nt2 + 4 * gq);
+#pragma unroll
+        for (int tt = 0; tt < 4; ++tt) zv[nt2][tt] = *(const v2u*)(proj + (tok0 + 16 * tt + ln) * PLD + C_AZ + 32 * wave + 16 * nt2 + 4 * gq);
+    }
+    asm volatile("" ::: "memory");
     {
         const f32x4 lg = *(const f32x4*)(inptr(I_ALG) + l * 256 + lane * 4), lb = *(const f32x4*)(inptr(I_ALB) + l * 256 + lane * 4);
         f32x4 v[8]; float sm[8];
 #pragma unroll
         for (int j = 0; j < 8; ++j) { v[j] = *(const LAS f32x4*)(CV + (wave * 8 + j) * 256 + lane * 4); sm[j] = (v[j][0] + v[j][1]) + (v[j][2] + v[j][3]); }
-#pragma unroll
-        for (int o = 1; o < 64; o <<= 1)
-#pragma unroll
-            for (int j = 0; j < 8; ++j) sm[j] += __shfl_xor(sm[j], o);
+        LN_REDUCE8(sm);
 #pragma unroll
         for (int j = 0; j < 8; ++j) { v[j] = v[j] - sm[j] * (1.f / 256.f); sm[j] = (v[j][0] * v[j][0] + v[j][1] * v[j][1]) + (v[j][2] * v[j][2] + v[j][3] * v[j][3]); }
-#pragma unroll
-        for (int o = 1; o < 64; o <<= 1)
-#pragma unroll
-            for (int j = 0; j < 8; ++j) sm[j] += __shfl_xor(sm[j], o);
+        LN_REDUCE8(sm);
 #pragma unroll
         for (int j = 0; j < 8; ++j) {
             const float rs = rsqf_(sm[j] * (1.f / 256.f) + 1e-6f);
@@ -763,15 +831,11 @@
     }
     __syncthreads();
     const bf16* gw = (const bf16*)(ws + WS_SMALL + (size_t)l * 262144);
-    const float* gb = inptr(I_APB) + l * 256;
-    bf16x8 afr[2][8]; v2u zv[2][4];
-#pragma unroll
-    for (int nt2 = 0; nt2 < 2; ++nt2) {
+    bf16x8 afr[2][8];
+#pragma unroll
+    for (int nt2 = 0; nt2 < 2; ++nt2)
 #pragma unroll
         for (int ks = 0; ks < 8; ++ks) afr[nt2][ks] = *(const bf16x8*)(gw + (size_t)(32 * wave + 16 * nt2 + ln) * 256 + 32 * ks + 8 * gq);
-#pragma unroll
-        for (int tt = 0; tt < 4; ++tt) zv[nt2][tt] = *(const v2u*)(proj + (tok0 + 16 * tt + ln) * PLD + C_AZ + 32 * wave + 16 * nt2 + 4 * gq);
-    }
 #pragma unroll
     for (int nt2 = 0; nt2 < 2; ++nt2) {
         const int n0 = 32 * wave + 16 * nt2;
@@ -786,7 +850,7 @@
                 acc[tt] = MFMA16(afr[nt2][ks], bfr, acc[tt]);
             }
         }
-        const f32x4 bias = *(const f32x4*)(gb + n0 + 4 * gq);
+        const f32x4 bias = pbias[nt2];
 #pragma unroll
         for (int tt = 0; tt < 4; ++tt) {
             const int t = 16 * tt + ln; const int nn = n0 + 4 * gq;
@@ -850,15 +914,23 @@
     const int lane = tid & 63, wave = tid >> 6, gq = lane >> 4, ln = lane & 15;
     const bf16* ap = xb + (size_t)(ci * 64 + ln) * DM + 128 * wave + 8 * gq;
     const bf16* bp = winT + (size_t)(3328 + ln) * DM + 128 * wave + 8 * gq;
+    const f32x4* pp = (const f32x4*)((const float*)(ws + WS_PART) + ((size_t)ci * 64 + (tid >> 3)) * 16);
+    const f32x4 p0 = pp[0], p1 = pp[1], p2 = pp[2], p3 = pp[3];
     f32x4 acc[4];
 #pragma unroll
     for (int mt = 0; mt < 4; ++mt) acc[mt] = (f32x4){0.f, 0.f, 0.f, 0.f};
+    bf16x8 afr_[4][4], bfr_[4];
 #pragma unroll
     for (int ks = 0; ks < 4; ++ks) {
-        const bf16x8 bfr = *(const bf16x8*)(bp + 32 * ks);
-#pragma unroll
-        for (int mt = 0; mt < 4; ++mt) acc[mt] = MFMA16(*(const bf16x8*)(ap + (size_t)mt * 16 * DM + 32 * ks), bfr, acc[mt]);
-    }
+        bfr_[ks] = *(const bf16x8*)(bp + 32 * ks);
+#pragma unroll
+        for (int mt = 0; mt < 4; ++mt) afr_[ks][mt] = *(const bf16x8*)(ap + (size_t)mt * 16 * DM + 32 * ks);
+    }
+    asm volatile("" ::: "memory"); __builtin_amdgcn_sched_barrier(0);
+#pragma unroll
+    for (int ks = 0; ks < 4; ++ks)
+#pragma unroll
+        for (int mt = 0; mt < 4; ++mt) acc[mt] = MFMA16(afr_[ks][mt], bfr_[ks], acc[mt]);
     __syncthreads();
     LAS f32x4* RED = (LAS f32x4*)lds;
 #pragma unroll
@@ -870,13 +942,11 @@
 #pragma unroll
         for (int w = 0; w < 8; ++w) s += ((const LAS float*)(RED + (w * 4 + mt) * 64 + l2))[r];
         const size_t tok = (size_t)ci * 64 + token;
-        const f32x4* pp = (const f32x4*)((const float*)(ws + WS_PART) + tok * 16);
-        const f32x4 p0 = pp[0], p1 = pp[1], p2 = pp[2], p3 = pp[3];
         const float ss = ((p0[0] + p0[1]) + (p0[2] + p0[3])) + ((p1[0] + p1[1]) + (p1[2] + p1[3])) + ((p2[0] + p2[1]) + (p2[2] + p2[3])) + ((p3[0] + p3[1]) + (p3[2] + p3[3]));
         ((float*)(ws + WS_AB))[tok * 8 + col] = s * rsqf_(ss * (1.0f / 1024.0f) + 1e-6f);
     }
 }
-constexpr int DL_GATES = 69632, DL_WT = 73728, DL_SS = 76800;
+constexpr int DL_GATES = 69632, DL_WT = 73728, DL_SS = 76800, DL_PS = 81920, DL_TP = 99328;
 __device__ __forceinline__ v4u pack8s(const float (&y)[8], float s) { v4u w; w.x = pk2(y[0] * s, y[1] * s); w.y = pk2(y[2] * s, y[3] * s); w.z = pk2(y[4] * s, y[5] * s); w.w = pk2(y[6] * s, y[7] * s); return w; }
 __device__ __forceinline__ void dl_raw_load(const bf16* proj, int b, int h, int n0, int k, int tid, v4u (&r)[4]) {
     const int n = n0 + k; const size_t tokb = (size_t)b * SEQ + n * 64;
@@ -913,6 +983,17 @@
 #pragma unroll
         for (int e = 0; e < 4; ++e) { const int ee = hh * 4 + e; y[ee] = siluf_(wa[e] * x3[ee] + wb[e] * x2[ee] + wc[e] * x1[ee] + wd[e] * x0[ee]); }
     }
+}
+__device__ __forceinline__ void dl_conv8r(const LAS unsigned char* R, const f32x4 (&w)[4][2], int i, int cc, float (&y)[8]) {
+    float x0[8], x1[8], x2[8], x3[8];
+    { const int r = i + 3; unpack8(*(const LAS v4u*)(R + r * 128 + ((cc ^ (r & 7)) << 4)), x0); }
+    { const int r = i + 2; unpack8(*(const LAS v4u*)(R + r * 128 + ((cc ^ (r & 7)) << 4)), x1); }
+    { const int r = i + 1; unpack8(*(const LAS v4u*)(R + r * 128 + ((cc ^ (r & 7)) << 4)), x2); }
+    { const int r = i;     unpack8(*(const LAS v4u*)(R + r * 128 + ((cc ^ (r & 7)) << 4)), x3); }
+#pragma unroll
+    for (int hh = 0; hh < 2; ++hh)
+#pragma unroll
+        for (int e = 0; e < 4; ++e) { const int ee = hh * 4 + e; y[ee] = siluf_(w[0][hh][e] * x3[ee] + w[1][hh][e] * x2[ee] + w[2][hh][e] * x1[ee] + w[3][hh][e] * x0[ee]); }
 }
 __device__ __forceinline__ void dn_local4(int l, unsigned char* ws, LAS unsigned char* lds, int grp, int tid) {
     asm volatile("" : "+v"(tid));
@@ -943,41 +1024,53 @@
         LAS unsigned char* RAW = lds;
         v4u rawr[4];
         dl_raw_load(proj, b, h, n0, 0, tid, rawr); dl_raw_write(RAW, 0, tid, rawr);
+        f32x4 wq_[4][2], wk_[4][2], wv_[4][2];
+#pragma unroll
+        for (int tp = 0; tp < 4; ++tp)
+#pragma unroll
+            for (int hh = 0; hh < 2; ++hh) { wq_[tp][hh] = *(const LAS f32x4*)(WT + tp * 64 + cc * 8 + hh * 4); wk_[tp][hh] = *(const LAS f32x4*)(WT + 256 + tp * 64 + cc * 8 + hh * 4); wv_[tp][hh] = *(const LAS f32x4*)(WT + 512 + tp * 64 + cc * 8 + hh * 4); }
 #pragma unroll 1
         for (int k = 0; k < 4; ++k) {
             const int n = n0 + k, buf = k & 1;
             unsigned char* scr = ws + WS_SCR + (size_t)(bh * 64 + n) * 40960;
             bf16* gKN = (bf16*)scr; bf16* gQD = (bf16*)(scr + 8192); bf16* gQN = (bf16*)(scr + 16384); bf16* gBKT = (bf16*)(scr + 24576); bf16* gBVT = (bf16*)(scr + 32768);
             bf16* gKDT = (bf16*)(ws + WS_MISC + MISC_BT) + (size_t)(bh * 64 + n) * 4096;
-            LDS_WAIT(); __syncthreads();
+            if (k == 0) { LDS_WAIT(); __syncthreads(); }
             if (k + 1 < 4) dl_raw_load(proj, b, h, n0, k + 1, tid, rawr);
+            asm volatile("" ::: "memory");
             float yq[8], yk[8], yv[8];
-            dl_conv8l(RAW + buf * 25728, WT, i, cc, yq); dl_conv8l(RAW + buf * 25728 + 8576, WT + 256, i, cc, yk); dl_conv8l(RAW + buf * 25728 + 17152, WT + 512, i, cc, yv);
+            dl_conv8r(RAW + buf * 25728, wq_, i, cc, yq); dl_conv8r(RAW + buf * 25728 + 8576, wk_, i, cc, yk); dl_conv8r(RAW + buf * 25728 + 17152, wv_, i, cc, yv);
             float sq = 0.f, sk = 0.f;
 #pragma unroll
             for (int e = 0; e < 8; ++e) { sq += yq[e] * yq[e]; sk += yk[e] * yk[e]; }
-            SS[cc * 64 + i] = sq; SS[512 + cc * 64 + i] = sk;
+            LAS float* SSk = SS + (k & 1) * 1024;
+            SSk[cc * 64 + i] = sq; SSk[512 + cc * 64 + i] = sk;
             if (k + 1 < 4) dl_raw_write(RAW, buf ^ 1, tid, rawr);
             LDS_WAIT(); __syncthreads();
             float tq = 0.f, tk = 0.f;
 #pragma unroll
-            for (int c2 = 0; c2 < 8; ++c2) { tq += SS[c2 * 64 + i]; tk += SS[512 + c2 * 64 + i]; }
+            for (int c2 = 0; c2 < 8; ++c2) { tq += SSk[c2 * 64 + i]; tk += SSk[512 + c2 * 64 + i]; }
             const float scq = 0.125f * rsqf_(tq + 1e-6f), sck = rsqf_(tk + 1e-6f);
             const float be = BE[k * 64 + i], eg = EG[k * 64 + i], ek = EK[k * 64 + i];
             *(v4u*)(gQN + i * 64 + cc * 8) = pack8s(yq, scq);
             *(v4u*)(gQD + i * 64 + cc * 8) = pack8s(yq, scq * eg);
             *(v4u*)(gKN + i * 64 + cc * 8) = pack8s(yk, sck);
             const float sb = sck * be * eg, sd = sck * ek;
+            LAS unsigned short* TP = (LAS unsigned short*)(lds + DL_TP + wave * 3072);
 #pragma unroll
             for (int e = 0; e < 8; ++e) {
-                gBKT[(cc * 8 + e) * 64 + i] = (bf16)f2bf(yk[e] * sb);
-                gKDT[(cc * 8 + e) * 64 + i] = (bf16)f2bf(yk[e] * sd);
-                gBVT[(cc * 8 + e) * 64 + i] = (bf16)f2bf(yv[e] * be);
-            }
+                TP[e * 64 + i] = (unsigned short)f2bf(yk[e] * sb);
+                TP[512 + e * 64 + i] = (unsigned short)f2bf(yk[e] * sd);
+                TP[1024 + e * 64 + i] = (unsigned short)f2bf(yv[e] * be);
+            }
+            LDS_WAIT();
+            *(v4u*)(gBKT + cc * 512 + i * 8) = *(const LAS v4u*)(TP + i * 8);
+            *(v4u*)(gKDT + cc * 512 + i * 8) = *(const LAS v4u*)(TP + 512 + i * 8);
+            *(v4u*)(gBVT + cc * 512 + i * 8) = *(const LAS v4u*)(TP + 1024 + i * 8);
         }
     }
     VM_WAIT(); __syncthreads();
-    const int k = wave >> 1, role = wave & 1, n = n0 + k;
+    const int k = wave & 3, role = wave >> 2, n = n0 + k;
     unsigned char* scr = ws + WS_SCR + (size_t)(bh * 64 + n) * 40960;
     bf16* gW = (bf16*)scr; bf16* gATT = (bf16*)(scr + 16384); bf16* gMN = (bf16*)(scr + 24576); bf16* gUT = (bf16*)(scr + 32768);
     bf16* gBT = (bf16*)(ws + WS_MISC + MISC_BT) + (size_t)(bh * 64 + n) * 4096;
@@ -986,10 +1079,12 @@
     const int foff = (ln * 64 + 8 * gq);
     {
         bf16x8 fk[4][2], fq[4][2];
+        const bf16* qsrc = role ? (const bf16*)gATT : (const bf16*)gW;
 #pragma unroll
         for (int t = 0; t < 4; ++t)
 #pragma unroll
-            for (int ks = 0; ks < 2; ++ks) { fk[t][ks] = *(const bf16x8*)(gW + foff + t * 1024 + ks * 32); if (role) fq[t][ks] = *(const bf16x8*)(gATT + foff + t * 1024 + ks * 32); else fq[t][ks] = fk[t][ks]; }
+            for (int ks = 0; ks < 2; ++ks) { fk[t][ks] = *(const bf16x8*)(gW + foff + t * 1024 + ks * 32); fq[t][ks] = *(const bf16x8*)(qsrc + foff + t * 1024 + ks * 32); }
+        asm volatile("" ::: "memory"); __builtin_amdgcn_sched_barrier(0);
 #pragma unroll
         for (int nt = 0; nt < 4; ++nt) {
             const int i = 16 * nt + ln; const float gci = GCk[i], bi = BEk[i];
@@ -1015,26 +1110,34 @@
     }
     LDS_WAIT(); __syncthreads();
     if (role == 0) {
+        __builtin_amdgcn_s_setprio(2);
         const int c = lane;
+        LAS float* PS = (LAS float*)(lds + DL_PS + k * 4352);
 #pragma unroll 1
         for (int bi = 0; bi < 4; ++bi) {
             float acc[16];
 #pragma unroll
             for (int ii = 0; ii < 16; ++ii) acc[ii] = (16 * bi + ii == c) ? 1.f : 0.f;
+            if (bi > 0) {
+                f32x4 pc[4];
+#pragma unroll
+                for (int nt = 0; nt < 4; ++nt) pc[nt] = (f32x4){0.f, 0.f, 0.f, 0.f};
 #pragma unroll 1
-            for (int bj = 0; bj < bi; ++bj) {
-                float tj[16];
-#pragma unroll
-                for (int jj = 0; jj < 16; ++jj) tj[jj] = TM[(16 * bj + jj) * 68 + c];
-#pragma unroll
-                for (int ii = 0; ii < 16; ++ii) {
-                    const LAS f32x4* lp = (const LAS f32x4*)(LM + (16 * bi + ii) * 68 + 16 * bj);
-                    const f32x4 l0 = lp[0], l1 = lp[1], l2 = lp[2], l3 = lp[3];
-                    float s2 = 0.f;
-#pragma unroll
-                    for (int e = 0; e < 4; ++e) { s2 += l0[e] * tj[e]; s2 += l1[e] * tj[4 + e]; s2 += l2[e] * tj[8 + e]; s2 += l3[e] * tj[12 + e]; }
-                    acc[ii] -= s2;
+                for (int bj = 0; bj < bi; ++bj) {
+#pragma unroll
+                    for (int ks = 0; ks < 4; ++ks) {
+                        const float a = LM[(16 * bi + ln) * 68 + 16 * bj + 4 * ks + gq];
+#pragma unroll
+                        for (int nt = 0; nt < 4; ++nt) { const float b2 = TM[(16 * bj + 4 * ks + gq) * 68 + 16 * nt + ln]; pc[nt] = __builtin_amdgcn_mfma_f32_16x16x4f32(a, b2, pc[nt], 0, 0, 0); }
+                    }
                 }
+#pragma unroll
+                for (int nt = 0; nt < 4; ++nt)
+#pragma unroll
+                    for (int r = 0; r < 4; ++r) PS[(4 * gq + r) * 68 + 16 * nt + ln] = pc[nt][r];
+                LDS_WAIT();
+#pragma unroll
+                for (int ii = 0; ii < 16; ++ii) acc[ii] -= PS[ii * 68 + c];
             }
 #pragma unroll
             for (int ii = 1; ii < 16; ++ii) {
@@ -1052,8 +1155,9 @@
             for (int ii = 0; ii < 16; ++ii) TM[(16 * bi + ii) * 68 + c] = acc[ii];
             LDS_WAIT();
         }
+        __builtin_amdgcn_s_setprio(0);
     } else {
-        s5_xloc(l, ws, grp, 2 * k, lane); s5_xloc(l, ws, grp, 2 * k + 1, lane);
+        s5_xloc2(l, ws, grp, k, lane);
     }
     __syncthreads();
     bf16x8 fA_[4][2], fB_[4][2], fv[4][2], fb[4][2];
@@ -1063,8 +1167,15 @@
         for (int ks = 0; ks < 2; ++ks) {
             fv[t][ks] = *(const bf16x8*)(gUT + foff + t * 1024 + ks * 32);
             fb[t][ks] = *(const bf16x8*)(gMN + foff + t * 1024 + ks * 32);
+            if (role != 0) fA_[t][ks] = *(const bf16x8*)(gBT + foff + t * 1024 + ks * 32);
+        }
+    asm volatile("" ::: "memory"); __builtin_amdgcn_sched_barrier(0);
+#pragma unroll
+    for (int t = 0; t < 4; ++t)
+#pragma unroll
+        for (int ks = 0; ks < 2; ++ks) {
             if (role == 0) { const LAS f32x4* tp = (const LAS f32x4*)(TM + (16 * t + ln) * 68 + 32 * ks + 8 * gq); fA_[t][ks] = pack8(tp[0], tp[1]); fB_[t][ks] = fA_[t][ks]; }
-            else { fA_[t][ks] = *(const bf16x8*)(gBT + foff + t * 1024 + ks * 32);
+            else {
                 float tv[8];
 #pragma unroll
                 for (int e = 0; e < 8; ++e) tv[e] = TM[(32 * ks + 8 * gq + e) * 68 + 16 * t + ln];
@@ -1112,7 +1223,7 @@
                 f32x4 ab2 = (f32x4){0.f, 0.f, 0.f, 0.f}, am = (f32x4){0.f, 0.f, 0.f, 0.f};
 #pragma unroll
                 for (int ks = 0; ks < 2; ++ks) { ab2 = MFMA16(fg[mt][ks], fv[nt][ks], ab2); am = MFMA16(fb[nt][ks], fg[mt][ks], am); }
-                *(v2u*)(gBT + (16 * nt + ln) * 64 + 16 * mt + 4 * gq) = pack4(ab2);
+                *(v2u*)(gBT + (16 * nt + ln) * 64 + 16 * gq + 4 * mt) = pack4(ab2);
                 *(v2u*)(gMN + (16 * mt + ln) * 64 + 32 * (nt >> 1) + 8 * gq + 4 * (nt & 1)) = pack4(-am);
             }
     }
@@ -1127,31 +1238,31 @@
     for (int t = 0; t < 4; ++t) S[t] = (f32x4){0.f, 0.f, 0.f, 0.f};
     const float eglv = ((const float*)(ws + WS_CTL + CTL_EGL))[bh * 64 + lane];
     const unsigned char* mbase = ws + WS_SCR + (size_t)(bh * 64) * 40960 + 24576 + (ln * 64 + 8 * gq) * 2;
-    const unsigned char* bbase = ws + WS_MISC + MISC_BT + (size_t)(bh * 64) * 8192 + ((16 * sv + ln) * 64 + 4 * gq) * 2;
+    const unsigned char* bbase = ws + WS_MISC + MISC_BT + (size_t)(bh * 64) * 8192 + ((16 * sv + ln) * 64 + 16 * gq) * 2;
     unsigned char* spbase = ws + WS_MISC + MISC_SP + (size_t)(bh * 64) * 8192 + ((16 * sv + ln) * 64 + 4 * gq) * 2;
 #pragma unroll
     for (int dt = 0; dt < 4; ++dt) *(v2u*)(spbase + dt * 32) = (v2u){0u, 0u};
-    bf16x8 fM[4][4][2]; v2u fB[4][4];
+    bf16x8 fM[4][4][2]; v4u fB[4][2];
 #pragma unroll
     for (int j = 0; j < 4; ++j)
 #pragma unroll
         for (int dt = 0; dt < 4; ++dt) {
 #pragma unroll
             for (int ks = 0; ks < 2; ++ks) fM[j][dt][ks] = *(const bf16x8*)(mbase + (size_t)j * 40960 + dt * 2048 + ks * 64);
-            fB[j][dt] = *(const v2u*)(bbase + (size_t)j * 8192 + dt * 32);
+            if (dt < 2) fB[j][dt] = *(const v4u*)(bbase + (size_t)j * 8192 + dt * 16);
         }
 #pragma unroll 1
     for (int n0 = 0; n0 < 64; n0 += 4) {
 #pragma unroll
         for (int j = 0; j < 4; ++j) {
             const int n = n0 + j;
-            const float eg = __shfl(eglv, n);
+            const float eg = __builtin_bit_cast(float, __builtin_amdgcn_readlane(__builtin_bit_cast(int, eglv), n));
             bf16x8 sf[2];
             sf[0] = pack8(S[0], S[1]); sf[1] = pack8(S[2], S[3]);
             f32x4 Sn[4];
 #pragma unroll
             for (int dt = 0; dt < 4; ++dt) {
-                const v2u bb = fB[j][dt];
+                const v4u b4 = fB[j][dt >> 1]; const v2u bb = (dt & 1) ? (v2u){b4.z, b4.w} : (v2u){b4.x, b4.y};
                 f32x4 a = S[dt] * eg + (f32x4){bflo(bb.x), bfhi(bb.x), bflo(bb.y), bfhi(bb.y)};
 #pragma unroll
                 for (int ks = 0; ks < 2; ++ks) a = MFMA16(fM[j][dt][ks], sf[ks], a);
@@ -1164,7 +1275,7 @@
             for (int dt = 0; dt < 4; ++dt) {
 #pragma unroll
                 for (int ks = 0; ks < 2; ++ks) fM[j][dt][ks] = *(const bf16x8*)(mbase + (size_t)np * 40960 + dt * 2048 + ks * 64);
-                fB[j][dt] = *(const v2u*)(bbase + (size_t)np * 8192 + dt * 32);
+                if (dt < 2) fB[j][dt] = *(const v4u*)(bbase + (size_t)np * 8192 + dt * 16);
             }
             if (n + 1 < 64) {
 #pragma unroll
@@ -1174,7 +1285,7 @@
     }
 }
 
-__device__ __forceinline__ void dn_out2(int l, unsigned char* ws, LAS unsigned char* VT, LAS float* SSX, int item, int k, int role, int lane) {
+__device__ __forceinline__ void dn_out2(int l, unsigned char* ws, LAS unsigned char* VT, LAS float* SSX, volatile LAS unsigned* FL, int item, int k, int role, int lane) {
     asm volatile("" : "+v"(lane));
     const int b = item >> 8, h = (item >> 6) & 3, n = item & 63;
     const int gq = lane >> 4, ln = lane & 15;
@@ -1192,10 +1303,11 @@
             fQ[t][ks] = *(const bf16x8*)(base + 8192 + foff + t * 2048 + ks * 64);
             fA[t][ks] = *(const bf16x8*)(base + 16384 + foff + t * 2048 + ks * 64);
         }
-    bf16x8 sf[2][2]; v2u uu[2][4], zv[2][4];
+    bf16x8 sf[2][2]; v2u uu[2][4], zv[2][4]; f32x4 ng4[2];
 #pragma unroll
     for (int s2 = 0; s2 < 2; ++s2) {
         const int sv = 2 * role + s2;
+        ng4[s2] = *(const f32x4*)(inptr(I_DNG) + l * 64 + 16 * sv + 4 * gq);
 #pragma unroll
         for (int ks = 0; ks < 2; ++ks) sf[s2][ks] = *(const bf16x8*)(sp + ((16 * sv + ln) * 64 + 32 * ks + 8 * gq) * 2);
 #pragma unroll
@@ -1247,8 +1359,10 @@
 #pragma unroll
         for (int nt = 0; nt < 4; ++nt) SSX[((k * 2 + role) * 4 + nt) * 16 + ln] = ss[nt];
     }
-    LDS_WAIT(); __syncthreads();
-    const float* ng = inptr(I_DNG) + l * 64;
+    LDS_WAIT();
+    FL[2 * k + role] = 1u;
+    { unsigned sp_ = 0u; while (FL[2 * k + (role ^ 1)] == 0u && ++sp_ < (1u << 22)) __builtin_amdgcn_s_sleep(1); }
+    asm volatile("" ::: "memory");
 #pragma unroll
     for (int nt = 0; nt < 4; ++nt) {
         const float tot = ss[nt] + SSX[((k * 2 + (role ^ 1)) * 4 + nt) * 16 + ln];
@@ -1257,7 +1371,7 @@
 #pragma unroll
         for (int s2 = 0; s2 < 2; ++s2) {
             const int v0 = 16 * (2 * role + s2) + 4 * gq;
-            const f32x4 g4 = *(const f32x4*)(ng + v0);
+            const f32x4 g4 = ng4[s2];
             const v2u z = zv[s2][nt];
             f32x4 r;
             r[0] = o[s2][nt][0] * rs * g4[0] * siluf_(bflo(z.x)); r[1] = o[s2][nt][1] * rs * g4[1] * siluf_(bfhi(z.x));
@@ -1290,6 +1404,7 @@
         for (int it = vcu; it < 256; it += G) s5_tables(ws0, lds, it, tid);
         __syncthreads();
         phase_prologue(args, ws0, lds, gw, NGW, wave, lane);
+        if (hi - lo > 1 && tid < 64 && bar.st[0] == 0u) xcd_barrier_complete_wave(bar.bar, bar.x, bar.st);
         __syncthreads();
     PH_END_
 #pragma nounroll
@@ -1334,8 +1449,20 @@
             }
         PH_END_
         PH_BEGIN(pb + 3)
-            { for (int it = (wave >> 1) * G + vcu; it < 1024; it += 4 * G) dn_out2(l, ws, lds + 102400 + wave * 2304, (LAS float*)(lds + 122880), it, wave >> 1, wave & 1, lane2); }
-            { for (int it = vcu; it < 256; it += G) s5_out(l, ws, lds, it, wave, lane2); }
+            {
+                volatile LAS unsigned* FL = (volatile LAS unsigned*)(lds + 124928);
+                if (lane2 == 0) FL[wave] = 0u;
+                LDS_WAIT(); __syncthreads();
+                const int dn_item = (wave >> 1) * G + vcu;
+                if (wave < 4) {
+                    dn_out2(l, ws, lds + 102400 + wave * 2304, (LAS float*)(lds + 122880), FL, dn_item, wave >> 1, wave & 1, lane2);
+                    s5_groups(l, ws, lds, vcu, wave, lane2);
+                } else {
+                    s5_groups(l, ws, lds, vcu, wave, lane2);
+                    dn_out2(l, ws, lds + 102400 + wave * 2304, (LAS float*)(lds + 122880), FL, dn_item, wave >> 1, wave & 1, lane2);
+                }
+                s5_glu(l, ws, lds, vcu, wave, lane2);
+            }
         PH_END_
         PH_BEGIN(pb + 7)
             pg8::Gemm g{(const pg8::bf16_t*)(ws + WS_MIXED), (const pg8::bf16_t*)(ws + WS_WOUT + (size_t)l * 2 * MiB), MTOK, DM, DM};
```

New measurement: 1.273 ms. -11.3%, faster.
